# Optimization experiments

Hardware: AMD Instinct MI355X
Metric: run time of the kernel (lower is better)

Reference implementation:

```python
"""Hybrid decoder trunk: DEPTH post-norm (DeepNorm) layers of a parallel-branch gated mixer.

Each layer:
  1. one combined input projection of the residual stream x (B,S,D) gives q/k/v columns for
     three causal token mixers plus three per-channel gate vectors:
       A differential attention (4 heads, two softmax maps per head, learned lambda,
         per-head RMSNorm, T5 relative bias),
       B stick-breaking attention (8 heads, sigmoid breaks in log space, strictly causal,
         no positional encoding),
       C dilated sliding-window attention (3 head groups x 4 heads, (window, dilation) =
         (128,1),(512,4),(2048,16), keys gathered by stride, group outputs of the same head slot
         combined by their softmax denominators, T5 relative bias);
     each branch is projected to D_MODEL, merged as sum_i sigmoid(gate_i) * branch_i, then one
     output projection; x <- LayerNorm(alpha * x + mixer(x)).
  2. squared-ReLU MLP plus gated per-layer input embedding:
     x <- LayerNorm(alpha * x + MLP(x) + sigmoid(x W_g) * (p[i] W_p)).
Inputs: x (BATCH, SEQ, D_MODEL), p (DEPTH, BATCH, SEQ, 256), stacked per-layer weights, one
relative-bias table (32, 16) shared by all layers. Output: (BATCH, SEQ, D_MODEL).
"""
import math
import jax, jax.numpy as jnp
from jax import lax
import numpy as np

D_MODEL = 1024
BATCH = 8
SEQ = 4096
DEPTH = 4

DA_HEADS = 4
DA_QK_DIM = 64
DA_V_DIM = 2 * DA_QK_DIM
SB_HEADS = 8
SB_DIM = 64
DIL_PAIRS = ((128, 1), (512, 4), (2048, 16))
DIL_GROUPS = len(DIL_PAIRS)
DIL_HEADS_PER_GROUP = 4
DIL_HEADS = DIL_GROUPS * DIL_HEADS_PER_GROUP
DIL_DIM = 128

N_BRANCHES = 3
Q_BLOCK = 128
D_FF = 4 * D_MODEL
PLE_DIM = 256
REL_BUCKETS = 32
REL_MAX_DIST = 2048
BIAS_HEADS = DA_HEADS + DIL_HEADS
DEEPNORM_ALPHA = (2 * DEPTH) ** 0.25
DEEPNORM_BETA = (8 * DEPTH) ** -0.25
LN_EPS = 1e-5
RMS_EPS = 1e-5

IN_SIZES = (
    DA_HEADS * 2 * DA_QK_DIM, DA_HEADS * 2 * DA_QK_DIM, DA_HEADS * DA_V_DIM,
    SB_HEADS * SB_DIM, SB_HEADS * SB_DIM, SB_HEADS * SB_DIM,
    DIL_HEADS * DIL_DIM, DIL_HEADS * DIL_DIM, DIL_HEADS * DIL_DIM,
    N_BRANCHES * D_MODEL,
)
VALUE_SLOTS = (2, 5, 8)
IN_COLS = sum(IN_SIZES)
DA_OUT = DA_HEADS * DA_V_DIM
SB_OUT = SB_HEADS * SB_DIM
DIL_OUT = DIL_HEADS_PER_GROUP * DIL_DIM


def _split_points():
    return [int(c) for c in np.cumsum(IN_SIZES)[:-1]]


def layer_norm(x, g, b):
    xf = x.astype(jnp.float32)
    mu = xf.mean(-1, keepdims=True)
    var = jnp.square(xf - mu).mean(-1, keepdims=True)
    return ((xf - mu) * lax.rsqrt(var + LN_EPS) * g + b).astype(x.dtype)


def rel_bucket(dist):
    """T5 causal bucket of a non-negative query-minus-key distance (int32)."""
    max_exact = REL_BUCKETS // 2
    d = jnp.maximum(dist, 0)
    log_ratio = jnp.log(jnp.maximum(d, 1).astype(jnp.float32) / max_exact) / math.log(REL_MAX_DIST / max_exact)
    large = max_exact + (log_ratio * (REL_BUCKETS - max_exact)).astype(jnp.int32)
    return jnp.where(d < max_exact, d, jnp.minimum(large, REL_BUCKETS - 1))


def diff_attention(q, k, v, lam, norm_g, bias_table, lam_init):
    """q,k: (B,S,H,2,dqk); v: (B,S,H,dv); bias_table (REL_BUCKETS,H). Returns (B,S,H*dv)."""
    B, S, H, _, d = q.shape
    nblk = S // Q_BLOCK
    scale = d ** -0.5
    q = q.transpose(0, 2, 3, 1, 4)
    k = k.transpose(0, 2, 3, 1, 4)
    vt = v.transpose(0, 2, 1, 3)
    qb = q.reshape(B, H, 2, nblk, Q_BLOCK, d).transpose(3, 0, 1, 2, 4, 5)
    k_pos = jnp.arange(S)

    def block(args):
        qi, i = args
        q_pos = i * Q_BLOCK + jnp.arange(Q_BLOCK)
        rel = q_pos[:, None] - k_pos[None, :]
        bias = bias_table[rel_bucket(rel)].transpose(2, 0, 1).astype(jnp.float32)
        logits = jnp.einsum('bhmqd,bhmkd->bhmqk', qi, k).astype(jnp.float32) * scale
        logits = jnp.where(rel >= 0, logits + bias[None, :, None], -jnp.inf)
        prob = jax.nn.softmax(logits, axis=-1)
        w = prob[:, :, 0] - lam * prob[:, :, 1]
        return jnp.einsum('bhqk,bhkd->bhqd', w.astype(vt.dtype), vt)

    o = lax.map(block, (qb, jnp.arange(nblk)))
    o = o.transpose(1, 0, 3, 2, 4).reshape(B, S, H, -1).astype(jnp.float32)
    o = o * lax.rsqrt(jnp.mean(jnp.square(o), axis=-1, keepdims=True) + RMS_EPS) * norm_g
    o = o * (1.0 - lam_init)
    return o.reshape(B, S, -1).astype(v.dtype)


def stick_breaking_attention(q, k, v):
    """q,k,v: (B,S,H,d). A[t,s] = sig(z_ts) prod_{s<j<t} (1 - sig(z_tj)), s < t. Returns (B,S,H*d)."""
    B, S, H, d = q.shape
    nblk = S // Q_BLOCK
    scale = d ** -0.5
    qb = q.reshape(B, nblk, Q_BLOCK, H, d).transpose(1, 0, 3, 2, 4)
    kt = k.transpose(0, 2, 1, 3)
    vt = v.transpose(0, 2, 1, 3)
    k_pos = jnp.arange(S)

    def block(args):
        qi, i = args
        q_pos = i * Q_BLOCK + jnp.arange(Q_BLOCK)
        before = k_pos[None, :] < q_pos[:, None]
        z = jnp.einsum('bhqd,bhkd->bhqk', qi, kt).astype(jnp.float32) * scale
        log_keep = jnp.where(before, jax.nn.log_sigmoid(-z), 0.0)
        later = lax.cumsum(log_keep, axis=3, reverse=True) - log_keep
        a = jnp.where(before, jnp.exp(jax.nn.log_sigmoid(z) + later), 0.0)
        return jnp.einsum('bhqk,bhkd->bhqd', a.astype(vt.dtype), vt)

    o = lax.map(block, (qb, jnp.arange(nblk)))
    return o.transpose(1, 0, 3, 2, 4).reshape(B, S, H * d)


def dilated_group(q, k, v, bias_table, window, dilation):
    """Causal dilated window for one head group. q,k,v: (B,S,Hg,dh).
    Query t reads t, t-d, ..., t-window. Returns output (B,S,Hg,dh) and log-denominator (B,S,Hg)."""
    B, S, H, dh = q.shape
    n = window // dilation
    L = -(-S // dilation)
    Lp = -(-L // n) * n
    nb = Lp // n

    def to_strided(a):
        a = jnp.pad(a, ((0, 0), (0, Lp * dilation - S), (0, 0), (0, 0)))
        a = a.reshape(B, Lp, dilation, H, dh).transpose(0, 2, 3, 1, 4)
        return a.reshape(B, dilation, H, nb, n, dh)

    def with_prev(a):
        prev = jnp.pad(a, ((0, 0), (0, 0), (0, 0), (1, 0), (0, 0), (0, 0)))[:, :, :, :-1]
        return jnp.concatenate([prev, a], axis=4)

    qs = to_strided(q)
    kb = with_prev(to_strided(k))
    vb = with_prev(to_strided(v))
    steps = jnp.arange(n)[:, None] + n - jnp.arange(2 * n)[None, :]
    valid_local = (steps >= 0) & (steps <= n)
    no_prev = (jnp.arange(nb)[:, None, None] == 0) & (jnp.arange(2 * n)[None, None, :] < n)
    valid = valid_local[None] & ~no_prev
    bias = bias_table[rel_bucket(steps * dilation)].transpose(2, 0, 1).astype(jnp.float32)
    logits = jnp.einsum('brhcqd,brhckd->brhcqk', qs, kb).astype(jnp.float32) * dh ** -0.5
    logits = jnp.where(valid, logits + bias[None, None, :, None], -jnp.inf)
    lse = jax.nn.logsumexp(logits, axis=-1)
    prob = jnp.exp(logits - lse[..., None])
    o = jnp.einsum('brhcqk,brhckd->brhcqd', prob.astype(vb.dtype), vb)
    o = o.reshape(B, dilation, H, Lp, dh).transpose(0, 3, 1, 2, 4).reshape(B, Lp * dilation, H, dh)[:, :S]
    lse = lse.reshape(B, dilation, H, Lp).transpose(0, 3, 1, 2).reshape(B, Lp * dilation, H)[:, :S]
    return o, lse


def dilated_attention(q, k, v, bias_table):
    """q,k,v: (B,S,G,Hg,dh); bias_table (REL_BUCKETS, G*Hg). Group outputs of the same head slot
    are combined with weights proportional to their softmax denominators. Returns (B,S,Hg*dh)."""
    B, S = q.shape[:2]
    outs, lses = [], []
    for g, (window, dilation) in enumerate(DIL_PAIRS):
        cols = bias_table[:, g * DIL_HEADS_PER_GROUP:(g + 1) * DIL_HEADS_PER_GROUP]
        o, lse = dilated_group(q[:, :, g], k[:, :, g], v[:, :, g], cols, window, dilation)
        outs.append(o)
        lses.append(lse)
    wts = jax.nn.softmax(jnp.stack(lses, axis=0), axis=0)
    o = wts[0][..., None] * outs[0] + wts[1][..., None] * outs[1] + wts[2][..., None] * outs[2]
    return o.reshape(B, S, -1).astype(q.dtype)


def mixer(x, w_in, da_lambda, da_norm, w_branch_da, w_branch_sb, w_branch_dil, w_out, rel_bias, lam_init):
    B, S, D = x.shape
    proj = x @ w_in
    (da_q, da_k, da_v, sb_q, sb_k, sb_v, dl_q, dl_k, dl_v, gates) = jnp.split(proj, _split_points(), axis=-1)
    lam_f = da_lambda.astype(jnp.float32)
    lam = jnp.exp(jnp.sum(lam_f[0] * lam_f[1])) - jnp.exp(jnp.sum(lam_f[2] * lam_f[3])) + lam_init
    o_da = diff_attention(da_q.reshape(B, S, DA_HEADS, 2, DA_QK_DIM),
                          da_k.reshape(B, S, DA_HEADS, 2, DA_QK_DIM),
                          da_v.reshape(B, S, DA_HEADS, DA_V_DIM),
                          lam, da_norm, rel_bias[:, :DA_HEADS], lam_init)
    o_sb = stick_breaking_attention(sb_q.reshape(B, S, SB_HEADS, SB_DIM),
                                    sb_k.reshape(B, S, SB_HEADS, SB_DIM),
                                    sb_v.reshape(B, S, SB_HEADS, SB_DIM))
    dil_shape = (B, S, DIL_GROUPS, DIL_HEADS_PER_GROUP, DIL_DIM)
    o_dl = dilated_attention(dl_q.reshape(dil_shape), dl_k.reshape(dil_shape), dl_v.reshape(dil_shape),
                             rel_bias[:, DA_HEADS:])
    g = jax.nn.sigmoid(gates).reshape(B, S, N_BRANCHES, D)
    merged = (g[:, :, 0] * (o_da @ w_branch_da) + g[:, :, 1] * (o_sb @ w_branch_sb)
              + g[:, :, 2] * (o_dl @ w_branch_dil))
    return merged @ w_out


def setup_inputs(seed: int = 0) -> dict:
    key = jax.random.key(seed)
    ks = jax.random.split(key, 20)
    f32 = jnp.float32
    nrm = lambda k, shape, s: jax.random.normal(k, shape, f32) * s
    col_scale = jnp.concatenate([jnp.full((s,), DEEPNORM_BETA if idx in VALUE_SLOTS else 1.0, f32)
                                 for idx, s in enumerate(IN_SIZES)])
    return {
        "x": nrm(ks[0], (BATCH, SEQ, D_MODEL), 1.0),
        "p": nrm(ks[1], (DEPTH, BATCH, SEQ, PLE_DIM), 1.0),
        "w_in": nrm(ks[2], (DEPTH, D_MODEL, IN_COLS), D_MODEL ** -0.5) * col_scale,
        "da_lambda": nrm(ks[3], (DEPTH, 4, DA_QK_DIM), 0.1),
        "da_norm": 1.0 + nrm(ks[4], (DEPTH, DA_V_DIM), 0.02),
        "w_branch_da": nrm(ks[5], (DEPTH, DA_OUT, D_MODEL), DA_OUT ** -0.5),
        "w_branch_sb": nrm(ks[6], (DEPTH, SB_OUT, D_MODEL), SB_OUT ** -0.5),
        "w_branch_dil": nrm(ks[7], (DEPTH, DIL_OUT, D_MODEL), DIL_OUT ** -0.5),
        "w_out": nrm(ks[8], (DEPTH, D_MODEL, D_MODEL), D_MODEL ** -0.5 * DEEPNORM_BETA),
        "ln1_g": 1.0 + nrm(ks[9], (DEPTH, D_MODEL), 0.02),
        "ln1_b": nrm(ks[10], (DEPTH, D_MODEL), 0.02),
        "w_up": nrm(ks[11], (DEPTH, D_MODEL, D_FF), D_MODEL ** -0.5),
        "w_down": nrm(ks[12], (DEPTH, D_FF, D_MODEL), D_FF ** -0.5 * DEEPNORM_BETA),
        "w_ple_gate": nrm(ks[13], (DEPTH, D_MODEL, D_MODEL), D_MODEL ** -0.5),
        "w_ple": nrm(ks[14], (DEPTH, PLE_DIM, D_MODEL), PLE_DIM ** -0.5 * DEEPNORM_BETA),
        "ln2_g": 1.0 + nrm(ks[15], (DEPTH, D_MODEL), 0.02),
        "ln2_b": nrm(ks[16], (DEPTH, D_MODEL), 0.02),
        "rel_bias": nrm(ks[17], (REL_BUCKETS, BIAS_HEADS), 0.3),
    }


def reference(x, p, w_in, da_lambda, da_norm, w_branch_da, w_branch_sb, w_branch_dil, w_out,
              ln1_g, ln1_b, w_up, w_down, w_ple_gate, w_ple, ln2_g, ln2_b, rel_bias):
    for i in range(DEPTH):
        lam_init = 0.8 - 0.6 * math.exp(-0.3 * i)
        m = mixer(x, w_in[i], da_lambda[i], da_norm[i], w_branch_da[i], w_branch_sb[i],
                  w_branch_dil[i], w_out[i], rel_bias, lam_init)
        x = layer_norm(DEEPNORM_ALPHA * x + m, ln1_g[i], ln1_b[i])
        hid = jax.nn.relu(x @ w_up[i])
        c = jnp.square(hid) @ w_down[i]
        ple = jax.nn.sigmoid(x @ w_ple_gate[i]) * (p[i] @ w_ple[i])
        x = layer_norm(DEEPNORM_ALPHA * x + c + ple, ln2_g[i], ln2_b[i])
    return x
```

## Files before the change

### kernel.hip

```cpp
#include <hip/hip_runtime.h>
#include <hip/hip_cooperative_groups.h>
#include <cstdio>
#include <cstdint>
#include <cmath>
namespace cg = cooperative_groups;
namespace pg8 {
#define PG8_LAS __attribute__((address_space(3)))
typedef unsigned short bf16_t;
typedef short bf16x8 __attribute__((ext_vector_type(8)));
typedef float f32x4 __attribute__((ext_vector_type(4)));
typedef unsigned u32x4 __attribute__((ext_vector_type(4)));
constexpr int BM = 256, BK = 64, HALF = 128, HTB = HALF * BK * 2  , STAGE_BYTES = 8 * HTB, NXCD = 8, WGM = 8;

__host__ __device__ __forceinline__ int lds_byte(int r, int c) { const int st = (r >> 4) * 2 + (c >> 5), rr = r & 15, cc = c & 31, ob = rr * 64 + cc * 2; return st * 1024 + (ob ^ (((ob >> 9) & 1) << 5)); }
__host__ __device__ __forceinline__ void stage_rc(int b, int& R, int& C) { const int st = b / 1024, sb = b % 1024, swz = sb ^ (((sb >> 9) & 1) << 5); R = (st >> 1) * 16 + swz / 64; C = (st & 1) * 32 + (swz % 64) / 2; }
__host__ __device__ __forceinline__ int perm32(int rho) { const int n = rho >> 4, i = rho & 15; return 8 * (i >> 2) + 4 * n + (i & 3); }

struct Unit { int pm, pn; };
struct Gemm { const bf16_t* A; const bf16_t* Bt; int M, N, K; };

struct StaticOrder {
    int nM, nN, nwg, G, c;
    __host__ __device__ void init(int M, int N, int G_, int c_) { nM = M / BM; nN = N / BM; nwg = nM * nN; G = G_; c = c_; }
    __host__ __device__ bool next(int i, Unit& u) const {
        const long L = (long)i * G + c; if (L >= nwg) return false;
        int wgid = (int)L; { const int q = nwg / NXCD, r = nwg % NXCD, xcd = wgid % NXCD, off = wgid / NXCD; wgid = (xcd < r ? xcd * (q + 1) : r * (q + 1) + (xcd - r) * q) + off; }
        const int nig = WGM * nN, gid = wgid / nig, fm = gid * WGM, gsz = (nM - fm) < WGM ? (nM - fm) : WGM;
        u.pm = fm + ((wgid % nig) % gsz); u.pn = (wgid % nig) / gsz; return true;
    }
    __device__ __forceinline__ void a_ready(const Unit&) const {}
    __device__ __forceinline__ void done(const Unit&) const {}
};

__device__ __forceinline__ unsigned cvt_pk_bf16(float lo, float hi) { unsigned r; asm volatile("v_cvt_pk_bf16_f32 %0, %1, %2" : "=v"(r) : "v"(lo), "v"(hi)); return r; }
typedef float f32x2 __attribute__((ext_vector_type(2)));
typedef unsigned u32x2 __attribute__((ext_vector_type(2)));
__device__ __forceinline__ float fsigmoid(float x) { return __builtin_amdgcn_rcpf(1.0f + __expf(-x)); }

struct EpiB {
    static constexpr bool PERM = true, AFTER_DRAIN = false;
    int mode; bf16_t* QK; bf16_t* VT; bf16_t* GT; bf16_t* HID; int Mc;
    __device__ __forceinline__ void operator()(const f32x4 (&acc)[2][2][4][2], const Unit& u, int wr, int wc, int fr, int fq) const {
        const int row0 = u.pm * BM + wr * 64 + fr; const int cl = wc * 32 + 8 * fq; const int pn = u.pn;
        int kind, dt;
        if (mode == 1) { kind = 3; dt = pn; }
        else if (pn < 12) { const int s = pn >> 1, o = pn & 1;
            if (s == 2) { kind = 1; dt = o; } else if (s == 5) { kind = 1; dt = 2 + o; } else { kind = 0; dt = (s < 2 ? s * 2 : (s - 1) * 2) + o; } }
        else if (pn < 24) { kind = 0; dt = 8 + (pn - 12); }
        else if (pn < 30) { kind = 1; dt = 4 + (pn - 24); }
        else { kind = 2; dt = pn - 30; }
        if (kind == 1) {
            const int ld = dt < 6 ? 0 : (dt < 8 ? 2 : 4);
#pragma unroll
            for (int ai = 0; ai < 2; ++ai)
#pragma unroll
                for (int m = 0; m < 4; ++m) {
                    const int t = row0 + ai * HALF + m * 16; const int s = t & 4095;
                    const int pt = (t & ~4095) + (s & ((1 << ld) - 1)) * (4096 >> ld) + (s >> ld);
#pragma unroll
                    for (int bj = 0; bj < 2; ++bj)
#pragma unroll
                        for (int n = 0; n < 2; ++n) { const f32x4 v = acc[ai][bj][m][n];
                            bf16_t* p = VT + (size_t)(dt * 256 + bj * HALF + cl + 4 * n) * Mc + pt;
                            const unsigned w0 = cvt_pk_bf16(v[0], v[1]), w1 = cvt_pk_bf16(v[2], v[3]);
                            p[0] = (bf16_t)(w0 & 0xffffu); p[(size_t)Mc] = (bf16_t)(w0 >> 16); p[2 * (size_t)Mc] = (bf16_t)(w1 & 0xffffu); p[3 * (size_t)Mc] = (bf16_t)(w1 >> 16); }
                }
            return;
        }
        bf16_t* base; int ldc;
        if (kind == 0) { base = QK; ldc = 5120; } else if (kind == 2) { base = GT; ldc = 3072; } else { base = HID; ldc = 4096; }
        base += dt * 256 + cl;
#pragma unroll
        for (int ai = 0; ai < 2; ++ai)
#pragma unroll
            for (int m = 0; m < 4; ++m) { bf16_t* rowp = base + (size_t)(row0 + ai * HALF + m * 16) * ldc;
#pragma unroll
                for (int bj = 0; bj < 2; ++bj) { f32x4 v0 = acc[ai][bj][m][0], v1 = acc[ai][bj][m][1];
                    if (kind == 2) {
#pragma unroll
                        for (int e = 0; e < 4; ++e) { v0[e] = fsigmoid(v0[e]); v1[e] = fsigmoid(v1[e]); } }
                    else if (kind == 3) {
#pragma unroll
                        for (int e = 0; e < 4; ++e) { const float a = fmaxf(v0[e], 0.f), b = fmaxf(v1[e], 0.f); v0[e] = a * a; v1[e] = b * b; } }
                    u32x4 w; w.x = cvt_pk_bf16(v0[0], v0[1]); w.y = cvt_pk_bf16(v0[2], v0[3]); w.z = cvt_pk_bf16(v1[0], v1[1]); w.w = cvt_pk_bf16(v1[2], v1[3]);
                    *(u32x4*)(rowp + bj * HALF) = w; } }
    }
};

struct EpiF {
    static constexpr bool PERM = false, AFTER_DRAIN = false;
    int mode; float* F; const float* X; float* Y; const bf16_t* GT; bf16_t* OB; int gofs; int rowoff; float alpha;
    __device__ __forceinline__ void operator()(const f32x4 (&acc)[2][2][4][2], const Unit& u, int wr, int wc, int fr, int fq) const {
        const int row0 = u.pm * BM + wr * 64 + fr; const int col0 = u.pn * BM + wc * 32 + 4 * fq;
#pragma unroll
        for (int ai = 0; ai < 2; ++ai)
#pragma unroll
            for (int m = 0; m < 4; ++m) { const int row = row0 + ai * HALF + m * 16;
#pragma unroll
                for (int bj = 0; bj < 2; ++bj)
#pragma unroll
                    for (int n = 0; n < 2; ++n) { const int col = col0 + bj * HALF + n * 16; const f32x4 v = acc[ai][bj][m][n];
                        const size_t o = (size_t)row * 1024 + col;
                        if (mode <= 2) {
                            const u32x2 gw = *(const u32x2*)(GT + (size_t)row * 3072 + gofs + col);
                            f32x4 g; g[0] = __uint_as_float(gw.x << 16); g[1] = __uint_as_float(gw.x & 0xffff0000u); g[2] = __uint_as_float(gw.y << 16); g[3] = __uint_as_float(gw.y & 0xffff0000u);
                            f32x4 r = g * v;
                            if (mode >= 1) r += *(const f32x4*)(F + o);
                            if (mode <= 1) *(f32x4*)(F + o) = r;
                            else { u32x2 w; w.x = cvt_pk_bf16(r[0], r[1]); w.y = cvt_pk_bf16(r[2], r[3]); *(u32x2*)(OB + o) = w; }
                        } else if (mode == 3) {
                            const size_t og = o + (size_t)rowoff * 1024;
                            *(f32x4*)(Y + og) = *(const f32x4*)(X + og) * alpha + v;
                        } else if (mode == 4) {
                            f32x4 r; r[0] = fsigmoid(v[0]); r[1] = fsigmoid(v[1]); r[2] = fsigmoid(v[2]); r[3] = fsigmoid(v[3]);
                            *(f32x4*)(F + o) = r;
                        } else if (mode == 5) {
                            *(f32x4*)(Y + o) = *(const f32x4*)(Y + o) * alpha + *(const f32x4*)(F + o) * v;
                        } else {
                            *(f32x4*)(Y + o) = *(const f32x4*)(Y + o) + v;
                        }
                    }
                asm volatile("" ::: "memory"); }
    }
};
template <class Epi, class Sched, bool ALIGN_EPI = false, bool SP2 = false>
__device__ __forceinline__ void gemm_phase(PG8_LAS unsigned char* lds, const Gemm g, const Sched& S, const Epi& E, const int tid_in) {
    const int tid = tid_in, wid = __builtin_amdgcn_readfirstlane(tid >> 6), lane = tid & 63, wr = wid >> 2, wc = wid & 3, fr = lane & 15, fq = lane >> 4;
    const int K = g.K, nt = K / BK;
    unsigned voffA[2], voffB[2];
#pragma unroll
    for (int i = 0; i < 2; ++i) { int R, C; stage_rc(tid * 16 + i * 8192, R, C); const int Rb = Epi::PERM ? ((R & ~31) + perm32(R & 31)) : R;
        voffA[i] = (unsigned)(R * K + C) * 2u; voffB[i] = (unsigned)(Rb * K + C) * 2u; }
    const size_t kstep = (size_t)(BK * 2);
    const size_t hstep = (size_t)HALF * K * 2;
    const size_t tstep = 2 * hstep;
    const unsigned ldsw = (unsigned)wid * 1024u;
    const int aoff = lds_byte(wr * 64 + fr, fq * 8), boff = lds_byte(wc * 32 + fr, fq * 8);
#define PG8_SA(b, h) (((b) * 2 + (h)) * HTB)
#define PG8_SB(b, h) ((4 + (b) * 2 + (h)) * HTB)
#define PG8_STAGE(bufoff, gbase, voff) do { _Pragma("unroll") for (int _i = 0; _i < 2; ++_i) \
        __builtin_amdgcn_global_load_lds((const unsigned*)((const char*)(gbase) + (voff)[_i]), (PG8_LAS unsigned*)(lds + (bufoff) + ldsw + _i * 8192), 16, 0, 0); } while (0)
#define PG8_LDA(dst, b, h) do { _Pragma("unroll") for (int m = 0; m < 4; ++m) _Pragma("unroll") for (int k = 0; k < 2; ++k) dst[m][k] = *(const PG8_LAS bf16x8*)(lds + PG8_SA(b, h) + aoff + m * 2048 + k * 1024); } while (0)
#define PG8_LDB(dst, b, h) do { _Pragma("unroll") for (int n = 0; n < 2; ++n) _Pragma("unroll") for (int k = 0; k < 2; ++k) dst[n][k] = *(const PG8_LAS bf16x8*)(lds + PG8_SB(b, h) + boff + n * 2048 + k * 1024); } while (0)
#define PG8_MMA(ai, bj, At, Bt) do { __builtin_amdgcn_s_setprio(1); _Pragma("unroll") for (int m = 0; m < 4; ++m) _Pragma("unroll") for (int n = 0; n < 2; ++n) _Pragma("unroll") for (int k = 0; k < 2; ++k) \
        acc[ai][bj][m][n] = __builtin_amdgcn_mfma_f32_16x16x32_bf16(Bt[n][k], At[m][k], acc[ai][bj][m][n], 0, 0, 0); __builtin_amdgcn_s_setprio(0); } while (0)
#define PG8_WAIT_V(n) asm volatile("s_waitcnt vmcnt(" #n ")" ::: "memory")
#define PG8_WAIT_L(n) asm volatile("s_waitcnt lgkmcnt(" #n ")" ::: "memory")
#define PG8_BAR __builtin_amdgcn_s_barrier()
#define PG8_SCHED __builtin_amdgcn_sched_barrier(0)
    Unit cur, nxt; int ui = 0;
    if (!S.next(0, cur)) return;
    f32x4 acc[2][2][4][2];
#pragma unroll
    for (int a = 0; a < 2; ++a)
#pragma unroll
        for (int b = 0; b < 2; ++b)
#pragma unroll
            for (int m = 0; m < 4; ++m)
#pragma unroll
                for (int n = 0; n < 2; ++n) acc[a][b][m][n] = (f32x4){0.f, 0.f, 0.f, 0.f};
    bf16x8 At[4][2], B0[2][2], B1[2][2];
    const char* cA = (const char*)g.A + (size_t)cur.pm * tstep; const char* cB = (const char*)g.Bt + (size_t)cur.pn * tstep;
    S.a_ready(cur);
    if constexpr (SP2) {
        PG8_STAGE(PG8_SB(0, 0), cB, voffB); PG8_STAGE(PG8_SB(0, 1), cB + hstep, voffB); PG8_STAGE(PG8_SA(0, 0), cA, voffA); PG8_STAGE(PG8_SA(0, 1), cA + hstep, voffA);
        if (wr == 1) PG8_BAR;
        PG8_WAIT_V(2); PG8_BAR;
        PG8_STAGE(PG8_SB(1, 0), cB + kstep, voffB); PG8_STAGE(PG8_SA(1, 0), cA + kstep, voffA); PG8_STAGE(PG8_SB(1, 1), cB + hstep + kstep, voffB);
        PG8_WAIT_V(6); PG8_BAR;
    } else {
        PG8_STAGE(PG8_SB(0, 0), cB, voffB); PG8_STAGE(PG8_SA(0, 0), cA, voffA); PG8_STAGE(PG8_SB(0, 1), cB + hstep, voffB); PG8_STAGE(PG8_SA(0, 1), cA + hstep, voffA);
        if (wr == 1) PG8_BAR;
        PG8_WAIT_V(4); PG8_BAR;
        PG8_STAGE(PG8_SB(1, 0), cB + kstep, voffB); PG8_STAGE(PG8_SA(1, 0), cA + kstep, voffA); PG8_STAGE(PG8_SB(1, 1), cB + hstep + kstep, voffB);
        PG8_WAIT_V(6); PG8_BAR;
    }
    for (;;) {
        const bool has_next = S.next(ui + 1, nxt);
        const char* nA = has_next ? (const char*)g.A + (size_t)nxt.pm * tstep : cA; const char* nB = has_next ? (const char*)g.Bt + (size_t)nxt.pn * tstep : cB;
        for (int t = 0; t < nt; t += 2) {
            const bool last = (t == nt - 2);
            const char* a1 = cA + (size_t)(t + 1) * kstep;
            const char* a2 = last ? nA : cA + (size_t)(t + 2) * kstep; const char* b2 = last ? nB : cB + (size_t)(t + 2) * kstep;
            const char* a3 = a2 + kstep; const char* b3 = b2 + kstep;
            if (last && has_next) S.a_ready(nxt);
            if constexpr (SP2) {
            PG8_LDB(B0, 0, 0); PG8_LDB(B1, 0, 1); PG8_SCHED; PG8_LDA(At, 0, 0); PG8_STAGE(PG8_SA(1, 1), a1 + hstep, voffA);
            PG8_WAIT_V(8); PG8_WAIT_L(0); PG8_BAR; PG8_MMA(0, 0, At, B0); PG8_MMA(0, 1, At, B1); PG8_BAR; PG8_SCHED;
            PG8_LDA(At, 0, 1); PG8_STAGE(PG8_SB(0, 0), b2, voffB); PG8_STAGE(PG8_SB(0, 1), b2 + hstep, voffB); PG8_STAGE(PG8_SA(0, 0), a2, voffA);
            PG8_WAIT_V(8); PG8_WAIT_L(0); PG8_BAR; PG8_MMA(1, 0, At, B0); PG8_MMA(1, 1, At, B1); PG8_BAR; PG8_SCHED;
            PG8_LDB(B0, 1, 0); PG8_LDB(B1, 1, 1); PG8_SCHED; PG8_LDA(At, 1, 0); PG8_STAGE(PG8_SA(0, 1), a2 + hstep, voffA);
            PG8_WAIT_V(8); PG8_WAIT_L(0); PG8_BAR; PG8_MMA(0, 0, At, B0); PG8_MMA(0, 1, At, B1); PG8_BAR; PG8_SCHED;
            PG8_LDA(At, 1, 1); PG8_STAGE(PG8_SB(1, 0), b3, voffB); PG8_STAGE(PG8_SB(1, 1), b3 + hstep, voffB); PG8_STAGE(PG8_SA(1, 0), a3, voffA);
            PG8_WAIT_V(8); PG8_WAIT_L(0); PG8_BAR; PG8_MMA(1, 0, At, B0); PG8_MMA(1, 1, At, B1); PG8_BAR; PG8_SCHED;
            } else {
            PG8_LDB(B0, 0, 0); PG8_SCHED; PG8_LDA(At, 0, 0); PG8_STAGE(PG8_SA(1, 1), a1 + hstep, voffA);
            PG8_WAIT_L(8); PG8_BAR; PG8_WAIT_L(0); PG8_MMA(0, 0, At, B0); PG8_BAR; PG8_SCHED;
            PG8_LDB(B1, 0, 1); PG8_STAGE(PG8_SB(0, 0), b2, voffB);
            PG8_BAR; PG8_WAIT_L(0); PG8_MMA(0, 1, At, B1); PG8_BAR;
            PG8_LDA(At, 0, 1); PG8_STAGE(PG8_SA(0, 0), a2, voffA);
            PG8_BAR; PG8_WAIT_L(0); PG8_MMA(1, 0, At, B0); PG8_BAR; PG8_SCHED;
            PG8_STAGE(PG8_SB(0, 1), b2 + hstep, voffB);
            PG8_WAIT_V(6); PG8_BAR; PG8_MMA(1, 1, At, B1); PG8_BAR;
            PG8_LDB(B0, 1, 0); PG8_SCHED; PG8_LDA(At, 1, 0); PG8_STAGE(PG8_SA(0, 1), a2 + hstep, voffA);
            PG8_WAIT_L(8); PG8_BAR; PG8_WAIT_L(0); PG8_MMA(0, 0, At, B0); PG8_BAR; PG8_SCHED;
            PG8_LDB(B1, 1, 1); PG8_STAGE(PG8_SB(1, 0), b3, voffB);
            PG8_BAR; PG8_WAIT_L(0); PG8_MMA(0, 1, At, B1); PG8_BAR;
            PG8_LDA(At, 1, 1); PG8_STAGE(PG8_SA(1, 0), a3, voffA);
            PG8_BAR; PG8_WAIT_L(0); PG8_MMA(1, 0, At, B0); PG8_BAR; PG8_SCHED;
            PG8_STAGE(PG8_SB(1, 1), b3 + hstep, voffB);
            PG8_WAIT_V(6); PG8_BAR; PG8_MMA(1, 1, At, B1); PG8_BAR;
            }
        }
        if constexpr (ALIGN_EPI) { if (wr == 0) PG8_BAR; }
        if constexpr (!Epi::AFTER_DRAIN) { E(acc, cur, wr, wc, fr, fq); S.done(cur); }
        if (!has_next) break;
#pragma unroll
        for (int a = 0; a < 2; ++a)
#pragma unroll
            for (int b = 0; b < 2; ++b)
#pragma unroll
                for (int m = 0; m < 4; ++m)
#pragma unroll
                    for (int n = 0; n < 2; ++n) acc[a][b][m][n] = (f32x4){0.f, 0.f, 0.f, 0.f};
        cur = nxt; cA = nA; cB = nB; ++ui;
        if constexpr (ALIGN_EPI) { if (wr == 1) PG8_BAR; }
    }
    PG8_WAIT_V(0);
    if constexpr (!ALIGN_EPI) { if (wr == 0) PG8_BAR; }
    PG8_BAR;
    if constexpr (Epi::AFTER_DRAIN) { E.fused(acc, cur, wr, wc, fr, fq, lds, wid, lane); S.done(cur); }
#undef PG8_SA
#undef PG8_SB
#undef PG8_STAGE
#undef PG8_LDA
#undef PG8_LDB
#undef PG8_MMA
#undef PG8_WAIT_V
#undef PG8_WAIT_L
#undef PG8_BAR
#undef PG8_SCHED
}
}
namespace att {
#define LAS __attribute__((address_space(3)))
typedef unsigned short bf16_t;
typedef short bf16x8 __attribute__((ext_vector_type(8)));
typedef float f32x16 __attribute__((ext_vector_type(16)));
typedef float f32x4 __attribute__((ext_vector_type(4)));
typedef unsigned u32x4 __attribute__((ext_vector_type(4)));
typedef unsigned u32x2 __attribute__((ext_vector_type(2)));
constexpr float LOG2E = 1.4426950408889634f;
constexpr float NEG = -1.0e30f;
constexpr int LDQK = 5120;
__device__ __forceinline__ f32x16 mfma(bf16x8 a, bf16x8 b, f32x16 c) { return __builtin_amdgcn_mfma_f32_32x32x16_bf16(a, b, c, 0, 0, 0); }
__device__ __forceinline__ bf16x8 ld16(const bf16_t* p) { return *(const bf16x8*)p; }
__device__ __forceinline__ unsigned cvtpk(float lo, float hi) { typedef float f2 __attribute__((ext_vector_type(2))); typedef __bf16 b2 __attribute__((ext_vector_type(2))); f2 v = {lo, hi}; b2 b = __builtin_convertvector(v, b2); return __builtin_bit_cast(unsigned, b); }
__device__ __forceinline__ bf16x8 pack8(float a0, float a1, float a2, float a3, float a4, float a5, float a6, float a7) {
    u32x4 w; w.x = cvtpk(a0, a1); w.y = cvtpk(a2, a3); w.z = cvtpk(a4, a5); w.w = cvtpk(a6, a7); return __builtin_bit_cast(bf16x8, w); }
__device__ __forceinline__ float ex2(float x) { return __builtin_amdgcn_exp2f(x); }
__device__ __forceinline__ float lg2(float x) { return __builtin_amdgcn_logf(x); }
__device__ __forceinline__ int kperm(int m) { return ((m >> 4) << 4) | (((m >> 2) & 1) << 3) | (((m >> 3) & 1) << 2) | (m & 3); }
__device__ __forceinline__ int rel_bucket(int d) { if (d < 16) return d; const float lr = logf((float)d / 16.0f) / 4.852030263919617f; const int large = 16 + (int)(lr * 16.0f); return large < 31 ? large : 31; }
__device__ __forceinline__ float xchg32(float x, int hi) { const auto rr = __builtin_amdgcn_permlane32_swap(__float_as_uint(x), __float_as_uint(x), false, false); return __uint_as_float(hi ? rr[0] : rr[1]); }
#define KL(r, hi) (16 * ((r) >> 3) + 8 * (hi) + ((r) & 7))

#ifndef FAST1
#define FAST1 1
#endif
#ifndef FAST2
#define FAST2 1
#endif
constexpr int KROW = 272, VROW = 144, KBUF = 64 * KROW, VBUF = 128 * VROW;
__device__ __forceinline__ void attnA_unit(LAS unsigned char* lds, const bf16_t* QK, const bf16_t* VT, bf16_t* ODA, int Mc, int b, int h, int p,
                                           const float* lam4, const float* normg, const float* relb, float lam_init, int tid, int wave, int lane) {
    LAS float* tbl = (LAS float*)lds;
    LAS unsigned char* Kb = lds + 16640; LAS unsigned char* Vb = lds + 16640 + 2 * KBUF;
    asm volatile("" : "+v"(tid), "+v"(lane));
    LAS float* red = (LAS float*)(lds + 129024);
    __syncthreads();
    for (int d = tid; d < 4096 + 32; d += 512) tbl[d] = d < 32 ? 0.f : relb[rel_bucket(d - 32) * 16 + h] * LOG2E;
    if (tid < 128) red[tid] = lam4[(tid & 63) + 2 * (tid & 64)] * lam4[64 + (tid & 63) + 2 * (tid & 64)];
    const int hi = lane >> 5, ql = lane & 31;
    const int sb = (wave < 4) ? (4 * p + wave) : (4 * (31 - p) + 3 - (wave - 4));
    const int qpos = sb * 32 + ql;
    const size_t tokbase = (size_t)b * 4096;
    const float SC = 0.125f * LOG2E;
    const int NT = 64 - 2 * p;
    const bf16_t* qrow = QK + (tokbase + qpos) * LDQK + h * 128 + hi * 8;
    bf16x8 qf[2][4];
#pragma unroll
    for (int mp = 0; mp < 2; ++mp)
#pragma unroll
        for (int st = 0; st < 4; ++st) qf[mp][st] = ld16(qrow + mp * 64 + st * 16);
    const bf16_t* kg = QK + (tokbase + (tid >> 4)) * LDQK + 512 + h * 128 + (tid & 15) * 8;
    const int kl_off = (tid >> 4) * KROW + (tid & 15) * 16;
    const bf16_t* vg = VT + (size_t)(h * 128 + (tid >> 3)) * Mc + tokbase + (tid & 7) * 8;
    const int vl_off = (tid >> 3) * VROW + (tid & 7) * 16;
    const int ka_off = kperm(ql) * KROW + hi * 16, va_off = ql * VROW + hi * 16;
    bf16x8 kp0, kp1, vp0, vp1;
    kp0 = ld16(kg); kp1 = ld16(kg + (size_t)32 * LDQK);
    *(LAS bf16x8*)(Kb + kl_off) = kp0; *(LAS bf16x8*)(Kb + kl_off + 32 * KROW) = kp1;
    __syncthreads();
    float mx[2] = {NEG, NEG}, sm[2] = {0.f, 0.f};
    for (int jt = 0; jt < NT; ++jt) {
        const LAS unsigned char* kb = Kb + (jt & 1) * KBUF;
        const bool more = jt + 1 < NT;
        if (more) { const bf16_t* g2 = kg + (size_t)(64 * (jt + 1)) * LDQK; kp0 = ld16(g2); kp1 = ld16(g2 + (size_t)32 * LDQK); }
        if (2 * jt <= sb) {
#pragma unroll
            for (int hf = 0; hf < 2; ++hf) {
                const LAS unsigned char* kr = kb + ka_off + hf * 32 * KROW;
                const int dbase = qpos - (2 * jt + hf) * 32 - 8 * hi;
                const LAS float* tp = tbl + (dbase + 32 - 23);
                f32x16 S[2];
#pragma unroll
                for (int mp = 0; mp < 2; ++mp) { f32x16 s = {0.f, 0.f, 0.f, 0.f, 0.f, 0.f, 0.f, 0.f, 0.f, 0.f, 0.f, 0.f, 0.f, 0.f, 0.f, 0.f};
#pragma unroll
                    for (int st = 0; st < 4; ++st) s = mfma(*(const LAS bf16x8*)(kr + mp * 128 + st * 32), qf[mp][st], s);
                    S[mp] = s; }
                float mt0 = NEG, mt1 = NEG;
#pragma unroll
                for (int r = 0; r < 16; ++r) { const int c = (r & 7) + 16 * (r >> 3); const float bb = tp[23 - c]; const bool ok = c <= dbase;
                    const float v0 = ok ? S[0][r] * SC + bb : NEG, v1 = ok ? S[1][r] * SC + bb : NEG; S[0][r] = v0; S[1][r] = v1; mt0 = fmaxf(mt0, v0); mt1 = fmaxf(mt1, v1); }
                const float mn0 = fmaxf(mx[0], mt0), mn1 = fmaxf(mx[1], mt1); float a0 = 0.f, a1 = 0.f;
#pragma unroll
                for (int r = 0; r < 16; ++r) { a0 += ex2(S[0][r] - mn0); a1 += ex2(S[1][r] - mn1); }
                sm[0] = sm[0] * ex2(mx[0] - mn0) + a0; mx[0] = mn0; sm[1] = sm[1] * ex2(mx[1] - mn1) + a1; mx[1] = mn1;
            }
        }
        if (more) { LAS unsigned char* kn = Kb + ((jt + 1) & 1) * KBUF; *(LAS bf16x8*)(kn + kl_off) = kp0; *(LAS bf16x8*)(kn + kl_off + 32 * KROW) = kp1; }
        __syncthreads();
    }
    float Mf[2], iL[2];
#pragma unroll
    for (int mp = 0; mp < 2; ++mp) { const float mo = xchg32(mx[mp], hi), so = xchg32(sm[mp], hi); const float M = fmaxf(mx[mp], mo);
        const float L = sm[mp] * ex2(mx[mp] - M) + so * ex2(mo - M); Mf[mp] = M; iL[mp] = 1.0f / L; }
    float s0 = 0.f, s1 = 0.f;
#pragma unroll 8
    for (int i = 0; i < 64; ++i) { s0 += red[i]; s1 += red[64 + i]; }
    const float lam = expf(s0) - expf(s1) + lam_init;
    const float c0 = iL[0], c1 = lam * iL[1];
    f32x16 O[4];
#pragma unroll
    for (int k = 0; k < 4; ++k) O[k] = (f32x16){0.f, 0.f, 0.f, 0.f, 0.f, 0.f, 0.f, 0.f, 0.f, 0.f, 0.f, 0.f, 0.f, 0.f, 0.f, 0.f};
    kp0 = ld16(kg); kp1 = ld16(kg + (size_t)32 * LDQK); vp0 = ld16(vg); vp1 = ld16(vg + (size_t)64 * Mc);
    *(LAS bf16x8*)(Kb + kl_off) = kp0; *(LAS bf16x8*)(Kb + kl_off + 32 * KROW) = kp1;
    *(LAS bf16x8*)(Vb + vl_off) = vp0; *(LAS bf16x8*)(Vb + vl_off + 64 * VROW) = vp1;
    __syncthreads();
    for (int jt = 0; jt < NT; ++jt) {
        const LAS unsigned char* kb = Kb + (jt & 1) * KBUF; const LAS unsigned char* vb = Vb + (jt & 1) * VBUF;
        const bool more = jt + 1 < NT;
        if (more) { const bf16_t* g2 = kg + (size_t)(64 * (jt + 1)) * LDQK; kp0 = ld16(g2); kp1 = ld16(g2 + (size_t)32 * LDQK);
                    const bf16_t* g3 = vg + 64 * (jt + 1); vp0 = ld16(g3); vp1 = ld16(g3 + (size_t)64 * Mc); }
        if (2 * jt <= sb) {
#pragma unroll
            for (int hf = 0; hf < 2; ++hf) {
                const LAS unsigned char* kr = kb + ka_off + hf * 32 * KROW;
                const int dbase = qpos - (2 * jt + hf) * 32 - 8 * hi;
                const LAS float* tp = tbl + (dbase + 32 - 23);
                f32x16 s0v = {0.f, 0.f, 0.f, 0.f, 0.f, 0.f, 0.f, 0.f, 0.f, 0.f, 0.f, 0.f, 0.f, 0.f, 0.f, 0.f}, s1v = s0v;
#pragma unroll
                for (int st = 0; st < 4; ++st) { s0v = mfma(*(const LAS bf16x8*)(kr + st * 32), qf[0][st], s0v); s1v = mfma(*(const LAS bf16x8*)(kr + 128 + st * 32), qf[1][st], s1v); }
                float w[16];
#pragma unroll
                for (int r = 0; r < 16; ++r) { const int c = (r & 7) + 16 * (r >> 3); const float bb = tp[23 - c];
                    const float e0 = ex2(s0v[r] * SC + (bb - Mf[0])), e1 = ex2(s1v[r] * SC + (bb - Mf[1]));
                    w[r] = c <= dbase ? (e0 * c0 - e1 * c1) : 0.f; }
                const bf16x8 pb0 = pack8(w[0], w[1], w[2], w[3], w[4], w[5], w[6], w[7]), pb1 = pack8(w[8], w[9], w[10], w[11], w[12], w[13], w[14], w[15]);
                const LAS unsigned char* vr = vb + va_off + hf * 64;
#pragma unroll
                for (int k = 0; k < 4; ++k) { O[k] = mfma(*(const LAS bf16x8*)(vr + k * 32 * VROW), pb0, O[k]); O[k] = mfma(*(const LAS bf16x8*)(vr + k * 32 * VROW + 32), pb1, O[k]); }
            }
        }
        if (more) { LAS unsigned char* kn = Kb + ((jt + 1) & 1) * KBUF; LAS unsigned char* vn = Vb + ((jt + 1) & 1) * VBUF;
            *(LAS bf16x8*)(kn + kl_off) = kp0; *(LAS bf16x8*)(kn + kl_off + 32 * KROW) = kp1; *(LAS bf16x8*)(vn + vl_off) = vp0; *(LAS bf16x8*)(vn + vl_off + 64 * VROW) = vp1; }
        __syncthreads();
    }
    float ss = 0.f;
#pragma unroll
    for (int k = 0; k < 4; ++k)
#pragma unroll
        for (int r = 0; r < 16; ++r) ss += O[k][r] * O[k][r];
    ss += xchg32(ss, hi);
    const float rs = (1.0f / sqrtf(ss * (1.0f / 128.0f) + 1e-5f)) * (1.0f - lam_init);
    bf16_t* orow = ODA + (tokbase + qpos) * 512 + h * 128 + 4 * hi;
#pragma unroll
    for (int k = 0; k < 4; ++k)
#pragma unroll
        for (int rr = 0; rr < 4; ++rr) { const int dv = 32 * k + 8 * rr; const f32x4 g = *(const f32x4*)(normg + dv + 4 * hi);
            u32x2 o; o.x = cvtpk(O[k][4 * rr] * rs * g[0], O[k][4 * rr + 1] * rs * g[1]); o.y = cvtpk(O[k][4 * rr + 2] * rs * g[2], O[k][4 * rr + 3] * rs * g[3]);
            *(u32x2*)(orow + dv) = o; }
}

__device__ __forceinline__ void attnB_unit(const bf16_t* QK, const bf16_t* VT, bf16_t* OSB, int Mc, int b, int h, int qb, int wave, int lane) {
    asm volatile("" : "+v"(lane));
    const int hi = lane >> 5, ql = lane & 31;
    const int sb = qb * 8 + wave; const int qpos = sb * 32 + ql;
    const size_t tokbase = (size_t)b * 4096;
    const float SC = 0.125f * LOG2E;
    const bf16_t* qrow = QK + (tokbase + qpos) * LDQK + 1024 + h * 64 + hi * 8;
    bf16x8 qf[4];
#pragma unroll
    for (int st = 0; st < 4; ++st) qf[st] = ld16(qrow + st * 16);
    const bf16_t* kbase = QK + (tokbase + kperm(ql)) * LDQK + 1536 + h * 64 + hi * 8;
    const bf16_t* vbase = VT + (size_t)(512 + h * 64 + ql) * Mc + tokbase + 8 * hi;
    f32x16 O[2];
#pragma unroll
    for (int k = 0; k < 2; ++k) O[k] = (f32x16){0.f, 0.f, 0.f, 0.f, 0.f, 0.f, 0.f, 0.f, 0.f, 0.f, 0.f, 0.f, 0.f, 0.f, 0.f, 0.f};
    float carry = 0.f;
    for (int j = sb; j >= 0; --j) {
        const bf16_t* kr = kbase + (size_t)(j * 32) * LDQK;
        f32x16 s = {0.f, 0.f, 0.f, 0.f, 0.f, 0.f, 0.f, 0.f, 0.f, 0.f, 0.f, 0.f, 0.f, 0.f, 0.f, 0.f};
#pragma unroll
        for (int st = 0; st < 4; ++st) s = mfma(ld16(kr + st * 16), qf[st], s);
        const int dbase = qpos - j * 32 - 8 * hi;
        float lk[16], zz[16];
#pragma unroll
        for (int r = 0; r < 16; ++r) { const int d = dbase - (r & 7) - 16 * (r >> 3); const float z2 = s[r] * SC;
            const float sp = fmaxf(z2, 0.f) + lg2(1.0f + ex2(-fabsf(z2)));
            lk[r] = d > 0 ? -sp : 0.f; zz[r] = d > 0 ? z2 : NEG; }
        float sf[16]; float T0 = 0.f, T1 = 0.f;
#pragma unroll
        for (int r = 7; r >= 0; --r) { sf[r] = T0; T0 += lk[r]; }
#pragma unroll
        for (int r = 15; r >= 8; --r) { sf[r] = T1; T1 += lk[r]; }
        const float P0 = xchg32(T0, hi), P1 = xchg32(T1, hi);
        const float add0 = carry + (hi == 0 ? (P0 + T1 + P1) : (P1 + T1));
        const float add1 = carry + (hi == 0 ? P1 : 0.f);
        float a[16];
#pragma unroll
        for (int r = 0; r < 16; ++r) a[r] = ex2(zz[r] + lk[r] + sf[r] + (r < 8 ? add0 : add1));
        const bf16x8 pb0 = pack8(a[0], a[1], a[2], a[3], a[4], a[5], a[6], a[7]), pb1 = pack8(a[8], a[9], a[10], a[11], a[12], a[13], a[14], a[15]);
        const bf16_t* vr = vbase + j * 32;
#pragma unroll
        for (int k = 0; k < 2; ++k) { O[k] = mfma(ld16(vr + (size_t)(k * 32) * Mc), pb0, O[k]); O[k] = mfma(ld16(vr + (size_t)(k * 32) * Mc + 16), pb1, O[k]); }
        carry += (T0 + T1) + (P0 + P1);
        if (__all(carry < -160.0f)) break;
    }
    bf16_t* orow = OSB + (tokbase + qpos) * 512 + h * 64 + 4 * hi;
#pragma unroll
    for (int k = 0; k < 2; ++k)
#pragma unroll
        for (int rr = 0; rr < 4; ++rr) { u32x2 o; o.x = cvtpk(O[k][4 * rr], O[k][4 * rr + 1]); o.y = cvtpk(O[k][4 * rr + 2], O[k][4 * rr + 3]); *(u32x2*)(orow + 32 * k + 8 * rr) = o; }
}

__device__ __forceinline__ void attnC_unit(LAS float* tblC, const bf16_t* QK, const bf16_t* VT, float* SCR, float* LSE, bf16_t* ODL, int Mc, int b, int hh, int R,
                                           const float* relb, int tid, int wave, int lane) {
    asm volatile("" : "+v"(tid), "+v"(lane));
    __syncthreads();
    for (int i = tid; i < 3 * 129; i += 512) { const int g = i / 129, j = i - g * 129; tblC[g * 132 + j] = relb[rel_bucket(j << (2 * g)) * 16 + 4 + g * 4 + hh] * LOG2E; }
    __syncthreads();
    const int hi = lane >> 5, ql = lane & 31;
    const size_t tokbase = (size_t)b * 4096;
    const float SC = 0.08838834764831845f * LOG2E;
#pragma unroll 1
    for (int g = 0; g < 3; ++g) {
        const int ld = 2 * g, nmb = 16 >> ld;
#pragma unroll 1
        for (int tt = 0; tt < 2; ++tt) {
            const int t = wave * 2 + tt; const int res = t / nmb, mb = t - res * nmb;
            const int m0 = R * (512 >> ld) + 32 * mb;
            const int token = ((m0 + ql) << ld) + res;
            const bf16_t* qrow = QK + (tokbase + token) * LDQK + 2048 + g * 512 + hh * 128 + hi * 8;
            bf16x8 qf[8];
#pragma unroll
            for (int st = 0; st < 8; ++st) qf[st] = ld16(qrow + st * 16);
            f32x16 O[4];
#pragma unroll
            for (int k = 0; k < 4; ++k) O[k] = (f32x16){0.f, 0.f, 0.f, 0.f, 0.f, 0.f, 0.f, 0.f, 0.f, 0.f, 0.f, 0.f, 0.f, 0.f, 0.f, 0.f};
            const bf16_t* kbase = QK + (tokbase + res) * LDQK + 3584 + g * 512 + hh * 128 + hi * 8;
            const bf16_t* vbase = VT + (size_t)(1024 + g * 512 + hh * 128 + ql) * Mc + tokbase + res * (4096 >> ld) + 8 * hi;
            const LAS float* tg = tblC + g * 132;
            float M = NEG, Ll = 0.f;
            const int jt0 = m0 >= 128 ? 0 : ((128 - m0) >> 5);
#pragma unroll 1
            for (int jt = jt0; jt < 5; ++jt) {
                const int mt0 = m0 - 128 + 32 * jt;
                const bf16_t* kr = kbase + ((size_t)(mt0 + kperm(ql)) << ld) * LDQK;
                f32x16 s = {0.f, 0.f, 0.f, 0.f, 0.f, 0.f, 0.f, 0.f, 0.f, 0.f, 0.f, 0.f, 0.f, 0.f, 0.f, 0.f};
#pragma unroll
                for (int st = 0; st < 8; ++st) s = mfma(ld16(kr + st * 16), qf[st], s);
                const int jb = 128 - 32 * jt + ql - 8 * hi;
                float mt = NEG;
#pragma unroll
                for (int r = 0; r < 16; ++r) { const int jd = jb - ((r & 7) + 16 * (r >> 3));
                    const bool ok = (jd >= 0) && (jd <= 128);
                    const float v = ok ? s[r] * SC + tg[jd < 0 ? 0 : (jd > 128 ? 128 : jd)] : NEG; s[r] = v; mt = fmaxf(mt, v); }
                mt = fmaxf(mt, xchg32(mt, hi));
                const float mn = fmaxf(M, mt), al = ex2(M - mn); M = mn;
                float a = 0.f;
#pragma unroll
                for (int r = 0; r < 16; ++r) { const float e = ex2(s[r] - mn); s[r] = e; a += e; }
                Ll = Ll * al + a;
#pragma unroll
                for (int k = 0; k < 4; ++k)
#pragma unroll
                    for (int r = 0; r < 16; ++r) O[k][r] *= al;
                const bf16x8 pb0 = pack8(s[0], s[1], s[2], s[3], s[4], s[5], s[6], s[7]), pb1 = pack8(s[8], s[9], s[10], s[11], s[12], s[13], s[14], s[15]);
                const bf16_t* vr = vbase + mt0;
#pragma unroll
                for (int k = 0; k < 4; ++k) { O[k] = mfma(ld16(vr + (size_t)(k * 32) * Mc), pb0, O[k]); O[k] = mfma(ld16(vr + (size_t)(k * 32) * Mc + 16), pb1, O[k]); }
            }
            const float L = Ll + xchg32(Ll, hi);
            { const float iL = 1.0f / L;
#pragma unroll
              for (int k = 0; k < 4; ++k)
#pragma unroll
                for (int r = 0; r < 16; ++r) O[k][r] *= iL; }
            float lse = M + lg2(L);
            float* srow = SCR + (tokbase + token) * 512 + hh * 128 + 4 * hi;
            float* lp = LSE + (tokbase + token) * 4 + hh;
            if (g > 0) {
                const float lo = *lp; const float mxl = fmaxf(lo, lse);
                const float ea = ex2(lo - mxl), eb = ex2(lse - mxl); const float inv = 1.0f / (ea + eb);
                const float wa = ea * inv, wb = eb * inv; lse = mxl + lg2(ea + eb);
#pragma unroll
                for (int k = 0; k < 4; ++k)
#pragma unroll
                    for (int rr = 0; rr < 4; ++rr) { const f32x4 old = *(const f32x4*)(srow + 32 * k + 8 * rr);
#pragma unroll
                        for (int e = 0; e < 4; ++e) O[k][4 * rr + e] = wa * old[e] + wb * O[k][4 * rr + e]; }
            }
            if (g < 2) {
#pragma unroll
                for (int k = 0; k < 4; ++k)
#pragma unroll
                    for (int rr = 0; rr < 4; ++rr) *(f32x4*)(srow + 32 * k + 8 * rr) = (f32x4){O[k][4 * rr], O[k][4 * rr + 1], O[k][4 * rr + 2], O[k][4 * rr + 3]};
                if (hi == 0) *lp = lse;
            } else {
                bf16_t* orow = ODL + (tokbase + token) * 512 + hh * 128 + 4 * hi;
#pragma unroll
                for (int k = 0; k < 4; ++k)
#pragma unroll
                    for (int rr = 0; rr < 4; ++rr) { u32x2 o; o.x = cvtpk(O[k][4 * rr], O[k][4 * rr + 1]); o.y = cvtpk(O[k][4 * rr + 2], O[k][4 * rr + 3]); *(u32x2*)(orow + 32 * k + 8 * rr) = o; }
            }
        }
        if (g < 2) __syncthreads();
    }
}
}
constexpr int MTOK = 32768, DM = 1024, DFF = 4096, NPROJ = 10752, MC = 16384, NLAYER = 4;
constexpr size_t MiB = 1u << 20;
constexpr size_t WS_WIN = 1 * MiB, WS_WBR = 22 * MiB, WS_WOUT = 25 * MiB, WS_WUP = 27 * MiB, WS_WDOWN = 35 * MiB, WS_WG = 43 * MiB, WS_WP = 45 * MiB;
constexpr size_t WS_PB = 46 * MiB, WS_XB = 62 * MiB, WS_QK = 126 * MiB, WS_VT = 286 * MiB, WS_GT = 366 * MiB, WS_HID = 126 * MiB;
constexpr size_t WS_ODA = 462 * MiB, WS_OSB = 478 * MiB, WS_ODL = 494 * MiB, WS_SCR = 510 * MiB, WS_LSE = 542 * MiB, WS_MF = 543 * MiB, WS_MRG = 607 * MiB, WS_TMP = 462 * MiB, WS_END = 639 * MiB;
constexpr int LDS_BYTES = 143360;
constexpr float ALPHA = 1.681792830507429f;
typedef unsigned short bf16;
typedef unsigned v4u __attribute__((ext_vector_type(4)));
typedef float f32x4 __attribute__((ext_vector_type(4)));
__device__ __forceinline__ unsigned pk2(float lo, float hi) { return pg8::cvt_pk_bf16(lo, hi); }
__device__ __forceinline__ float wave_sum(float v, int lane) {
#pragma unroll
    for (int o = 1; o < 64; o <<= 1) v += __int_as_float(__builtin_amdgcn_ds_bpermute((lane ^ o) << 2, __float_as_int(v)));
    return v; }
__device__ __forceinline__ void transpose_item(const float* W, int K, int N, bf16* WT, LAS float* scr, int item, int lane) {
    const int nblk = N / 32, kb = item / nblk, nb = item - kb * nblk, k0 = 64 * kb, n0 = 32 * nb;
#pragma unroll 8
    for (int i = 0; i < 32; ++i) { const int kk = 2 * i + (lane >> 5); scr[kk * 33 + (lane & 31)] = W[(size_t)(k0 + kk) * N + n0 + (lane & 31)]; }
    asm volatile("s_waitcnt lgkmcnt(0)" ::: "memory");
    const int c = lane & 7;
#pragma unroll
    for (int j = 0; j < 4; ++j) { const int n = (lane >> 3) + 8 * j; const LAS float* s = scr + (8 * c) * 33 + n;
        v4u o; o.x = pk2(s[0 * 33], s[1 * 33]); o.y = pk2(s[2 * 33], s[3 * 33]); o.z = pk2(s[4 * 33], s[5 * 33]); o.w = pk2(s[6 * 33], s[7 * 33]);
        *(v4u*)(WT + (size_t)(n0 + n) * K + k0 + 8 * c) = o; }
    asm volatile("s_waitcnt lgkmcnt(0)" ::: "memory");
}
#define XB_TMO      128
#define XB_XCNT(j)  (256  + 64 * (j))
#define XB_XSUB(j)  (1280 + 64 * (j))
#define XB_XGEN(j)  (2304 + 64 * (j))
#define XB_TOP      3328
#define XB_TOPGEN   3392
#define XCD_BAR_WORDS 3456
#define XB_SPIN_CAP (1u << 18)

__device__ __forceinline__ unsigned xb_ld(unsigned* p)              { return __hip_atomic_load(p, __ATOMIC_RELAXED, __HIP_MEMORY_SCOPE_AGENT); }
__device__ __forceinline__ unsigned xb_add(unsigned* p, unsigned v) { return __hip_atomic_fetch_add(p, v, __ATOMIC_RELAXED, __HIP_MEMORY_SCOPE_AGENT); }
__device__ __forceinline__ unsigned xb_xcc_id() { return (unsigned)__builtin_amdgcn_s_getreg((3 << 11) | 20) & 0xFu; }
#define XB_SPIN(cond, bar) do { unsigned _sp = 0; while (cond) { __builtin_amdgcn_s_sleep(1); \
    if ((++_sp & 255u) == 0u) { if (xb_ld(&(bar)[XB_TMO])) break; if (_sp > XB_SPIN_CAP) { atomicAdd(&(bar)[XB_TMO], 1u); break; } } } } while (0)

struct XcdBarrier {
    unsigned* bar; unsigned x;
    volatile LAS unsigned* st;
};

__device__ __forceinline__ XcdBarrier xcd_barrier_post(unsigned* bar, volatile LAS unsigned* st) {
    XcdBarrier b; b.bar = bar; b.x = xb_xcc_id(); b.st = st;
    if (threadIdx.x == 0) (void)xb_add(&bar[XB_XCNT(b.x)], 1u);
    return b;
}
__device__ __forceinline__ void xcd_barrier_complete(unsigned* bar, unsigned x, unsigned& nloc, unsigned& nx) {
    const unsigned G = gridDim.x * gridDim.y * gridDim.z;
    unsigned sum, cnt, mine, sp = 0u;
    for (;;) {
        sum = 0u; cnt = 0u; mine = 0u;
#pragma unroll
        for (unsigned j = 0; j < 16; ++j) { const unsigned c = xb_ld(&bar[XB_XCNT(j)]); sum += c; cnt += (c > 0u) ? 1u : 0u; mine = (j == x) ? c : mine; }
        if (sum == G) break;
        __builtin_amdgcn_s_sleep(1);
        if ((++sp & 255u) == 0u) { if (xb_ld(&bar[XB_TMO])) break; if (sp > XB_SPIN_CAP) { atomicAdd(&bar[XB_TMO], 1u); break; } }
    }
    nloc = mine > 0u ? mine : 1u; nx = cnt > 0u ? cnt : 1u;
}

__device__ __forceinline__ void xcd_barrier(const XcdBarrier& b) {
    asm volatile("s_waitcnt vmcnt(0)" ::: "memory");
    __syncthreads();
    if (threadIdx.x == 0) {
        unsigned* bar = b.bar;
        __builtin_amdgcn_s_waitcnt(0);
        unsigned nloc = b.st[0], nx = b.st[1];
        if (nloc == 0u) { xcd_barrier_complete(bar, b.x, nloc, nx); b.st[0] = nloc; b.st[1] = nx; }
        const unsigned old = xb_add(&bar[XB_XSUB(b.x)], 1u);
        const unsigned gen = old / nloc;
        if (old + 1u == (gen + 1u) * nloc) {
            __builtin_amdgcn_fence(__ATOMIC_RELEASE, "agent");
            asm volatile("s_waitcnt vmcnt(0)" ::: "memory");
            const unsigned og = xb_add(&bar[XB_TOP], 1u);
            const unsigned tg = og / nx;
            if (og + 1u == (tg + 1u) * nx) xb_add(&bar[XB_TOPGEN], 1u);
            else XB_SPIN(xb_ld(&bar[XB_TOPGEN]) == tg, bar);
            __builtin_amdgcn_fence(__ATOMIC_ACQUIRE, "agent");
            xb_add(&bar[XB_XGEN(b.x)], 1u);
            asm volatile("s_waitcnt vmcnt(0)" ::: "memory");
        } else {
            XB_SPIN(xb_ld(&bar[XB_XGEN(b.x)]) == gen, bar);
            __builtin_amdgcn_fence(__ATOMIC_ACQUIRE, "agent");
            asm volatile("s_waitcnt vmcnt(0)" ::: "memory");
        }
    }
    __syncthreads();
}

struct Args { const float* in[18]; float* out; unsigned char* ws; };
constexpr int PTAB_OFF = 131072 + 4096;
__device__ __forceinline__ const float* ldptr(LAS unsigned char* lds, int i) {
    const unsigned long long v = ((LAS unsigned long long*)(lds + PTAB_OFF))[i];
    const unsigned lo = __builtin_amdgcn_readfirstlane((unsigned)v), hi = __builtin_amdgcn_readfirstlane((unsigned)(v >> 32));
    return (const float*)(((unsigned long long)hi << 32) | lo); }
__device__ __forceinline__ void convert_layer(unsigned char* ws, int layer, LAS unsigned char* lds, int gw, int NGW, int wave, int lane) {
    LAS float* scr = (LAS float*)(lds + wave * 16384);
    constexpr int I_IN = 16 * 336, I_BR = 8 * 32, I_O = 16 * 32, I_UP = 16 * 128, I_DN = 64 * 32, I_G = 16 * 32, I_P = 4 * 32;
    constexpr int NIT = I_IN + 3 * I_BR + I_O + I_UP + I_DN + I_G + I_P;
    for (int it = gw; it < NIT; it += NGW) {
        int r = it;
        if (r < I_IN) { transpose_item(ldptr(lds, 2) + (size_t)layer * 1024 * NPROJ, 1024, NPROJ, (bf16*)(ws + WS_WIN), scr, r, lane); continue; } r -= I_IN;
        if (r < 3 * I_BR) { const int br = r / I_BR; transpose_item(ldptr(lds, 5 + br) + (size_t)layer * 512 * 1024, 512, 1024, (bf16*)(ws + WS_WBR) + (size_t)br * 1024 * 512, scr, r - br * I_BR, lane); continue; } r -= 3 * I_BR;
        if (r < I_O) { transpose_item(ldptr(lds, 8) + (size_t)layer * 1024 * 1024, 1024, 1024, (bf16*)(ws + WS_WOUT), scr, r, lane); continue; } r -= I_O;
        if (r < I_UP) { transpose_item(ldptr(lds, 11) + (size_t)layer * 1024 * 4096, 1024, 4096, (bf16*)(ws + WS_WUP), scr, r, lane); continue; } r -= I_UP;
        if (r < I_DN) { transpose_item(ldptr(lds, 12) + (size_t)layer * 4096 * 1024, 4096, 1024, (bf16*)(ws + WS_WDOWN), scr, r, lane); continue; } r -= I_DN;
        if (r < I_G) { transpose_item(ldptr(lds, 13) + (size_t)layer * 1024 * 1024, 1024, 1024, (bf16*)(ws + WS_WG), scr, r, lane); continue; } r -= I_G;
        transpose_item(ldptr(lds, 14) + (size_t)layer * 256 * 1024, 256, 1024, (bf16*)(ws + WS_WP), scr, r, lane);
    }
    const float* ps = ldptr(lds, 1) + (size_t)layer * MTOK * 256; bf16* pd = (bf16*)(ws + WS_PB);
    for (size_t i = (size_t)gw * 64 + lane; i < (size_t)MTOK * 256 / 8; i += (size_t)NGW * 64) {
        const f32x4 u = *(const f32x4*)(ps + i * 8), v = *(const f32x4*)(ps + i * 8 + 4);
        v4u o; o.x = pk2(u[0], u[1]); o.y = pk2(u[2], u[3]); o.z = pk2(v[0], v[1]); o.w = pk2(v[2], v[3]); *(v4u*)(pd + i * 8) = o; }
}
__device__ __forceinline__ void ln_pass(float* Y, bf16* XB, const float* g, const float* bt, int gw, int NGW, int lane) {
    for (int m = gw; m < MTOK; m += NGW) {
        f32x4* yr = (f32x4*)(Y + (size_t)m * DM) + lane;
        f32x4 v[4]; float s = 0.f;
#pragma unroll
        for (int j = 0; j < 4; ++j) { v[j] = yr[64 * j]; s += (v[j][0] + v[j][1]) + (v[j][2] + v[j][3]); }
        const float mean = wave_sum(s, lane) * (1.f / DM); float s2 = 0.f;
#pragma unroll
        for (int j = 0; j < 4; ++j) { v[j] = v[j] - mean; s2 += (v[j][0] * v[j][0] + v[j][1] * v[j][1]) + (v[j][2] * v[j][2] + v[j][3] * v[j][3]); }
        const float rstd = 1.f / sqrtf(wave_sum(s2, lane) * (1.f / DM) + 1e-5f);
        unsigned long long* o8 = (unsigned long long*)(XB + (size_t)m * DM) + lane;
#pragma unroll
        for (int j = 0; j < 4; ++j) { const f32x4 gv = ((const f32x4*)g)[lane + 64 * j], bv = ((const f32x4*)bt)[lane + 64 * j];
            const f32x4 o = v[j] * rstd * gv + bv; yr[64 * j] = o;
            o8[64 * j] = (unsigned long long)pk2(o[0], o[1]) | ((unsigned long long)pk2(o[2], o[3]) << 32); }
    }
}

__global__ void __launch_bounds__(512, 2) mk_fwd(Args a) {
    extern __shared__ __attribute__((aligned(16))) unsigned char lds_raw[];
    LAS unsigned char* lds = (LAS unsigned char*)lds_raw;
    cg::grid_group grid = cg::this_grid();
    const int tid0 = threadIdx.x;
    const int G = gridDim.x, bid0 = blockIdx.x;
    const int NGW = G * 8;
    unsigned* const barw = (unsigned*)a.ws + 1024;
    if (bid0 == 0) for (int i = tid0; i < XCD_BAR_WORDS; i += 512) __hip_atomic_store(barw + i, 0u, __ATOMIC_RELAXED, __HIP_MEMORY_SCOPE_AGENT);
    volatile LAS unsigned* const bst = (volatile LAS unsigned*)(lds + PTAB_OFF + 256);
    if (tid0 < 2) bst[tid0] = 0u;
    if (tid0 == 0) { LAS unsigned long long* pt = (LAS unsigned long long*)(lds + PTAB_OFF);
#pragma unroll
        for (int i = 0; i < 18; ++i) pt[i] = (unsigned long long)a.in[i]; }
    __syncthreads();
    { const int lane = tid0 & 63, wave = __builtin_amdgcn_readfirstlane(tid0 >> 6), gw = bid0 * 8 + wave; unsigned char* ws = a.ws; bf16* XB = (bf16*)(ws + WS_XB);
      convert_layer(ws, 0, lds, gw, NGW, wave, lane);
      const float* xs = ldptr(lds, 0);
      for (size_t i = (size_t)gw * 64 + lane; i < (size_t)MTOK * DM / 8; i += (size_t)NGW * 64) {
          const f32x4 u = *(const f32x4*)(xs + i * 8), v = *(const f32x4*)(xs + i * 8 + 4);
          v4u o; o.x = pk2(u[0], u[1]); o.y = pk2(u[2], u[3]); o.z = pk2(v[0], v[1]); o.w = pk2(v[2], v[3]); *(v4u*)(XB + i * 8) = o; } }
    grid.sync();
    const XcdBarrier xbar = xcd_barrier_post(barw, bst);
#ifdef PROBE_ATT2
    int rep = 0;
#endif
    for (int step = 0; step < NLAYER * 18; ++step) {
        const int layer = step / 18, s = step - layer * 18;
        int tid = tid0; asm volatile("" : "+v"(tid));
        const int lane = tid & 63, wave = __builtin_amdgcn_readfirstlane(tid >> 6);
        int bid = bid0; asm volatile("" : "+s"(bid));
        const int gw = bid * 8 + wave;
        unsigned char* ws = a.ws; asm volatile("" : "+s"(ws));
        float* outp = a.out; asm volatile("" : "+s"(outp));
        bf16* XB = (bf16*)(ws + WS_XB);
        int kind = 3; bool sync = true;
        pg8::Gemm g{nullptr, nullptr, 0, 0, 0};
        pg8::EpiB EB{0, (bf16*)(ws + WS_QK), (bf16*)(ws + WS_VT), (bf16*)(ws + WS_GT), (bf16*)(ws + WS_HID), MC};
        pg8::EpiF EF{0, nullptr, nullptr, outp, (const bf16*)(ws + WS_GT), (bf16*)(ws + WS_MRG), 0, 0, ALPHA};
        int chunk = 0;
        if (s < 12) {
            chunk = s / 6; const int k = s - chunk * 6;
            if (k == 0) { kind = 0; g = pg8::Gemm{XB + (size_t)chunk * MC * DM, (const bf16*)(ws + WS_WIN), MC, NPROJ, DM}; EB.mode = 0; }
            else if (k == 1) { kind = 2; }
            else if (k <= 4) { kind = 1; const int br = k - 2; sync = (k == 4);
                g = pg8::Gemm{(const bf16*)(ws + WS_ODA + (size_t)br * 16 * MiB), (const bf16*)(ws + WS_WBR) + (size_t)br * 1024 * 512, MC, DM, 512};
                EF.mode = br; EF.F = (float*)(ws + WS_MF); EF.gofs = br * 1024; }
            else { kind = 1; sync = (chunk == 1);
                g = pg8::Gemm{(const bf16*)(ws + WS_MRG), (const bf16*)(ws + WS_WOUT), MC, DM, DM};
                EF.mode = 3; EF.X = (layer == 0) ? ldptr(lds, 0) : outp; EF.rowoff = chunk * MC; }
        } else if (s == 12) { kind = 3; }
        else if (s == 13) { kind = 0; sync = false; g = pg8::Gemm{XB, (const bf16*)(ws + WS_WUP), MTOK, DFF, DM}; EB.mode = 1; }
        else if (s == 14) { kind = 1; sync = false; g = pg8::Gemm{XB, (const bf16*)(ws + WS_WG), MTOK, DM, DM}; EF.mode = 4; EF.F = (float*)(ws + WS_TMP); }
        else if (s == 15) { kind = 1; g = pg8::Gemm{(const bf16*)(ws + WS_PB), (const bf16*)(ws + WS_WP), MTOK, DM, 256}; EF.mode = 5; EF.F = (float*)(ws + WS_TMP); }
        else if (s == 16) { kind = 1; g = pg8::Gemm{(const bf16*)(ws + WS_HID), (const bf16*)(ws + WS_WDOWN), MTOK, DM, DFF}; EF.mode = 6; }
        else { kind = 4; }

#ifndef NO_GEMMB
        if (kind == 0) { pg8::StaticOrder S; S.init(g.M, g.N, G, bid); pg8::gemm_phase<pg8::EpiB, pg8::StaticOrder, true, true>(lds, g, S, EB, tid); }
#else
        if (0) {}
#endif
#ifndef NO_GEMMF
        else if (kind == 1) { pg8::StaticOrder S; S.init(g.M, g.N, G, bid); pg8::gemm_phase<pg8::EpiF, pg8::StaticOrder, true, true>(lds, g, S, EF, tid); }
#endif
#ifndef NO_ATT
        else if (kind == 2) {
            const bf16* QK = (const bf16*)(ws + WS_QK); const bf16* VT = (const bf16*)(ws + WS_VT);
            const float lam_init = 0.8f - 0.6f * expf(-0.3f * (float)layer);
#ifndef NO_A
#ifdef PROBE_A2
            for (int rep = 0; rep < 2; ++rep)
#endif
            for (int u = bid; u < 256; u += G)
                att::attnA_unit(lds, QK, VT, (bf16*)(ws + WS_ODA), MC, u >> 6, (u >> 4) & 3, u & 15, ldptr(lds, 3) + layer * 256, ldptr(lds, 4) + layer * 128, ldptr(lds, 17), lam_init, tid, wave, lane);
#endif
#ifndef NO_C
            for (int u = bid; u < 128; u += G)
                att::attnC_unit((LAS float*)(lds + 126976), QK, VT, (float*)(ws + WS_SCR), (float*)(ws + WS_LSE), (bf16*)(ws + WS_ODL), MC, u >> 5, (u >> 3) & 3, u & 7, ldptr(lds, 17), tid, wave, lane);
#endif
#ifndef NO_B
            if (G > 128) { if (bid >= 128) for (int u = bid - 128; u < 512; u += G - 128) att::attnB_unit(QK, VT, (bf16*)(ws + WS_OSB), MC, u >> 7, (u >> 4) & 7, u & 15, wave, lane); }
            else for (int u = bid; u < 512; u += G) att::attnB_unit(QK, VT, (bf16*)(ws + WS_OSB), MC, u >> 7, (u >> 4) & 7, u & 15, wave, lane);
#endif
        }
#endif
        else if (kind == 3) { ln_pass(outp, XB, ldptr(lds, 9) + layer * DM, ldptr(lds, 10) + layer * DM, gw, NGW, lane); }
        else { ln_pass(outp, XB, ldptr(lds, 15) + layer * DM, ldptr(lds, 16) + layer * DM, gw, NGW, lane);
               if (layer + 1 < NLAYER) convert_layer(ws, layer + 1, lds, gw, NGW, wave, lane); }
#ifdef PROBE_ATT2
        if (kind == 2) { if (rep == 0) { rep = 1; --step; sync = false; } else rep = 0; }
#endif
        if (sync && step + 1 < NLAYER * 18) { xcd_barrier(xbar);
#ifdef PROBE_SYNC2
            xcd_barrier(xbar);
#endif
        }
    }
}

extern "C" void kernel_launch(void* const* d_in, const int* in_sizes, int n_in, void* d_out, int out_size, void* d_ws, size_t ws_size, hipStream_t stream) {
    static int grid = 0;
    if (grid == 0) {
        if (n_in != 18 || out_size != MTOK * DM || ws_size < WS_END) { fprintf(stderr, "kernel_launch: unexpected shapes (n_in %d out %d ws %zu)\n", n_in, out_size, ws_size); grid = -1; return; }
        int dev = 0, cus = 0, per_cu = 0;
        (void)hipGetDevice(&dev); (void)hipDeviceGetAttribute(&cus, hipDeviceAttributeMultiprocessorCount, dev);
        if (hipFuncSetAttribute((const void*)mk_fwd, hipFuncAttributeMaxDynamicSharedMemorySize, LDS_BYTES) != hipSuccess) { fprintf(stderr, "hipFuncSetAttribute failed\n"); grid = -1; return; }
        if (hipOccupancyMaxActiveBlocksPerMultiprocessor(&per_cu, (const void*)mk_fwd, 512, LDS_BYTES) != hipSuccess || per_cu < 1) { fprintf(stderr, "occupancy query says %d\n", per_cu); per_cu = 1; }
        (void)hipGetLastError();
        grid = cus;
    }
    if (grid < 0) return;
    Args a{};
    for (int i = 0; i < 18; ++i) a.in[i] = (const float*)d_in[i];
    a.out = (float*)d_out; a.ws = (unsigned char*)d_ws;
    void* args[] = {&a};
    hipError_t e = hipLaunchCooperativeKernel((const void*)mk_fwd, dim3(grid), dim3(512), args, LDS_BYTES, stream);
    if (e != hipSuccess) fprintf(stderr, "cooperative launch failed: %s (grid %d)\n", hipGetErrorString(e), grid);
}
```

Measured before the change: 12.37 ms.

## Split diff-attention query blocks across wave halves and tag pointers as global

The diff-attention unit is restructured so each 128-query block is one work unit, with the two wave halves each taking alternate 32-key sub-tiles. Partial softmax statistics are combined through LDS, and the unit count doubles to 512 with mirrored block pairing for load balance. The K/V prefetch loop is unrolled by two with explicit double buffers. Global pointers throughout the GEMM epilogues, LN, conversion and attention are cast to address space 1 so the compiler emits global rather than flat memory instructions. A PROBE_GEMM2 timing hook is also added. The aim is better attention parallelism and cheaper memory instructions, at the cost of extra LDS exchange and synchronisation.

After: 11.77 ms. 1.05x faster.

```diff
diff --git a/kernel.hip b/kernel.hip
--- a/kernel.hip
+++ b/kernel.hip
@@ -35,6 +35,7 @@
 __device__ __forceinline__ unsigned cvt_pk_bf16(float lo, float hi) { unsigned r; asm volatile("v_cvt_pk_bf16_f32 %0, %1, %2" : "=v"(r) : "v"(lo), "v"(hi)); return r; }
 typedef float f32x2 __attribute__((ext_vector_type(2)));
 typedef unsigned u32x2 __attribute__((ext_vector_type(2)));
+#define PGAS __attribute__((address_space(1)))
 __device__ __forceinline__ float fsigmoid(float x) { return __builtin_amdgcn_rcpf(1.0f + __expf(-x)); }
 
 struct EpiB {
@@ -61,7 +62,7 @@
                     for (int bj = 0; bj < 2; ++bj)
 #pragma unroll
                         for (int n = 0; n < 2; ++n) { const f32x4 v = acc[ai][bj][m][n];
-                            bf16_t* p = VT + (size_t)(dt * 256 + bj * HALF + cl + 4 * n) * Mc + pt;
+                            PGAS bf16_t* p = (PGAS bf16_t*)(VT + (size_t)(dt * 256 + bj * HALF + cl + 4 * n) * Mc + pt);
                             const unsigned w0 = cvt_pk_bf16(v[0], v[1]), w1 = cvt_pk_bf16(v[2], v[3]);
                             p[0] = (bf16_t)(w0 & 0xffffu); p[(size_t)Mc] = (bf16_t)(w0 >> 16); p[2 * (size_t)Mc] = (bf16_t)(w1 & 0xffffu); p[3 * (size_t)Mc] = (bf16_t)(w1 >> 16); }
                 }
@@ -83,7 +84,7 @@
 #pragma unroll
                         for (int e = 0; e < 4; ++e) { const float a = fmaxf(v0[e], 0.f), b = fmaxf(v1[e], 0.f); v0[e] = a * a; v1[e] = b * b; } }
                     u32x4 w; w.x = cvt_pk_bf16(v0[0], v0[1]); w.y = cvt_pk_bf16(v0[2], v0[3]); w.z = cvt_pk_bf16(v1[0], v1[1]); w.w = cvt_pk_bf16(v1[2], v1[3]);
-                    *(u32x4*)(rowp + bj * HALF) = w; } }
+                    *(PGAS u32x4*)(rowp + bj * HALF) = w; } }
     }
 };
 
@@ -102,22 +103,22 @@
                     for (int n = 0; n < 2; ++n) { const int col = col0 + bj * HALF + n * 16; const f32x4 v = acc[ai][bj][m][n];
                         const size_t o = (size_t)row * 1024 + col;
                         if (mode <= 2) {
-                            const u32x2 gw = *(const u32x2*)(GT + (size_t)row * 3072 + gofs + col);
+                            const u32x2 gw = *(const PGAS u32x2*)(GT + (size_t)row * 3072 + gofs + col);
                             f32x4 g; g[0] = __uint_as_float(gw.x << 16); g[1] = __uint_as_float(gw.x & 0xffff0000u); g[2] = __uint_as_float(gw.y << 16); g[3] = __uint_as_float(gw.y & 0xffff0000u);
                             f32x4 r = g * v;
-                            if (mode >= 1) r += *(const f32x4*)(F + o);
-                            if (mode <= 1) *(f32x4*)(F + o) = r;
-                            else { u32x2 w; w.x = cvt_pk_bf16(r[0], r[1]); w.y = cvt_pk_bf16(r[2], r[3]); *(u32x2*)(OB + o) = w; }
+                            if (mode >= 1) r += *(const PGAS f32x4*)(F + o);
+                            if (mode <= 1) *(PGAS f32x4*)(F + o) = r;
+                            else { u32x2 w; w.x = cvt_pk_bf16(r[0], r[1]); w.y = cvt_pk_bf16(r[2], r[3]); *(PGAS u32x2*)(OB + o) = w; }
                         } else if (mode == 3) {
                             const size_t og = o + (size_t)rowoff * 1024;
-                            *(f32x4*)(Y + og) = *(const f32x4*)(X + og) * alpha + v;
+                            *(PGAS f32x4*)(Y + og) = *(const PGAS f32x4*)(X + og) * alpha + v;
                         } else if (mode == 4) {
                             f32x4 r; r[0] = fsigmoid(v[0]); r[1] = fsigmoid(v[1]); r[2] = fsigmoid(v[2]); r[3] = fsigmoid(v[3]);
-                            *(f32x4*)(F + o) = r;
+                            *(PGAS f32x4*)(F + o) = r;
                         } else if (mode == 5) {
-                            *(f32x4*)(Y + o) = *(const f32x4*)(Y + o) * alpha + *(const f32x4*)(F + o) * v;
+                            *(PGAS f32x4*)(Y + o) = *(const PGAS f32x4*)(Y + o) * alpha + *(const PGAS f32x4*)(F + o) * v;
                         } else {
-                            *(f32x4*)(Y + o) = *(const f32x4*)(Y + o) + v;
+                            *(PGAS f32x4*)(Y + o) = *(const PGAS f32x4*)(Y + o) + v;
                         }
                     }
                 asm volatile("" ::: "memory"); }
@@ -254,7 +255,8 @@
 constexpr float NEG = -1.0e30f;
 constexpr int LDQK = 5120;
 __device__ __forceinline__ f32x16 mfma(bf16x8 a, bf16x8 b, f32x16 c) { return __builtin_amdgcn_mfma_f32_32x32x16_bf16(a, b, c, 0, 0, 0); }
-__device__ __forceinline__ bf16x8 ld16(const bf16_t* p) { return *(const bf16x8*)p; }
+#define GAS __attribute__((address_space(1)))
+__device__ __forceinline__ bf16x8 ld16(const bf16_t* p) { return *(const GAS bf16x8*)p; }
 __device__ __forceinline__ unsigned cvtpk(float lo, float hi) { typedef float f2 __attribute__((ext_vector_type(2))); typedef __bf16 b2 __attribute__((ext_vector_type(2))); f2 v = {lo, hi}; b2 b = __builtin_convertvector(v, b2); return __builtin_bit_cast(unsigned, b); }
 __device__ __forceinline__ bf16x8 pack8(float a0, float a1, float a2, float a3, float a4, float a5, float a6, float a7) {
     u32x4 w; w.x = cvtpk(a0, a1); w.y = cvtpk(a2, a3); w.z = cvtpk(a4, a5); w.w = cvtpk(a6, a7); return __builtin_bit_cast(bf16x8, w); }
@@ -271,8 +273,10 @@
 #ifndef FAST2
 #define FAST2 1
 #endif
+#define A_P1_TILE(JT, KBP) do { if (2 * (JT) + hfw <= sb) { { const LAS unsigned char* kr = (KBP) + ka_off; const int dbase = qpos - (2 * (JT) + hfw) * 32 - 8 * hi; const LAS float* tp = tbl + (dbase + 32 - 23); f32x16 S[2]; _Pragma("unroll") for (int mp = 0; mp < 2; ++mp) { f32x16 s = {0.f, 0.f, 0.f, 0.f, 0.f, 0.f, 0.f, 0.f, 0.f, 0.f, 0.f, 0.f, 0.f, 0.f, 0.f, 0.f}; _Pragma("unroll") for (int st = 0; st < 4; ++st) s = mfma(*(const LAS bf16x8*)(kr + mp * 128 + st * 32), qf[mp][st], s); S[mp] = s; } float mt0 = NEG, mt1 = NEG; _Pragma("unroll") for (int r = 0; r < 16; ++r) { const int c = (r & 7) + 16 * (r >> 3); const float bb = tp[23 - c]; const bool ok = c <= dbase; const float v0 = ok ? S[0][r] * SC + bb : NEG, v1 = ok ? S[1][r] * SC + bb : NEG; S[0][r] = v0; S[1][r] = v1; mt0 = fmaxf(mt0, v0); mt1 = fmaxf(mt1, v1); } const float mn0 = fmaxf(mx[0], mt0), mn1 = fmaxf(mx[1], mt1); float a0 = 0.f, a1 = 0.f; _Pragma("unroll") for (int r = 0; r < 16; ++r) { a0 += ex2(S[0][r] - mn0); a1 += ex2(S[1][r] - mn1); } sm[0] = sm[0] * ex2(mx[0] - mn0) + a0; mx[0] = mn0; sm[1] = sm[1] * ex2(mx[1] - mn1) + a1; mx[1] = mn1; } } } while (0)
+#define A_P2_TILE(JT, KBP, VBP) do { if (2 * (JT) + hfw <= sb) { { const LAS unsigned char* kr = (KBP) + ka_off; const int dbase = qpos - (2 * (JT) + hfw) * 32 - 8 * hi; const LAS float* tp = tbl + (dbase + 32 - 23); f32x16 s0v = {0.f, 0.f, 0.f, 0.f, 0.f, 0.f, 0.f, 0.f, 0.f, 0.f, 0.f, 0.f, 0.f, 0.f, 0.f, 0.f}, s1v = s0v; _Pragma("unroll") for (int st = 0; st < 4; ++st) { s0v = mfma(*(const LAS bf16x8*)(kr + st * 32), qf[0][st], s0v); s1v = mfma(*(const LAS bf16x8*)(kr + 128 + st * 32), qf[1][st], s1v); } float w[16]; _Pragma("unroll") for (int r = 0; r < 16; ++r) { const int c = (r & 7) + 16 * (r >> 3); const float bb = tp[23 - c]; const float e0 = ex2(s0v[r] * SC + (bb - Mf[0])), e1 = ex2(s1v[r] * SC + (bb - Mf[1])); w[r] = c <= dbase ? (e0 * c0 - e1 * c1) : 0.f; } const bf16x8 pb0 = pack8(w[0], w[1], w[2], w[3], w[4], w[5], w[6], w[7]), pb1 = pack8(w[8], w[9], w[10], w[11], w[12], w[13], w[14], w[15]); const LAS unsigned char* vr = (VBP) + va_off; _Pragma("unroll") for (int k = 0; k < 4; ++k) { O[k] = mfma(*(const LAS bf16x8*)(vr + k * 32 * VROW), pb0, O[k]); O[k] = mfma(*(const LAS bf16x8*)(vr + k * 32 * VROW + 32), pb1, O[k]); } } } } while (0)
 constexpr int KROW = 272, VROW = 144, KBUF = 64 * KROW, VBUF = 128 * VROW;
-__device__ __forceinline__ void attnA_unit(LAS unsigned char* lds, const bf16_t* QK, const bf16_t* VT, bf16_t* ODA, int Mc, int b, int h, int p,
+__device__ __forceinline__ void attnA_unit(LAS unsigned char* lds, const bf16_t* QK, const bf16_t* VT, bf16_t* ODA, int Mc, int b, int h, int blk,
                                            const float* lam4, const float* normg, const float* relb, float lam_init, int tid, int wave, int lane) {
     LAS float* tbl = (LAS float*)lds;
     LAS unsigned char* Kb = lds + 16640; LAS unsigned char* Vb = lds + 16640 + 2 * KBUF;
@@ -282,11 +286,11 @@
     for (int d = tid; d < 4096 + 32; d += 512) tbl[d] = d < 32 ? 0.f : relb[rel_bucket(d - 32) * 16 + h] * LOG2E;
     if (tid < 128) red[tid] = lam4[(tid & 63) + 2 * (tid & 64)] * lam4[64 + (tid & 63) + 2 * (tid & 64)];
     const int hi = lane >> 5, ql = lane & 31;
-    const int sb = (wave < 4) ? (4 * p + wave) : (4 * (31 - p) + 3 - (wave - 4));
+    const int sb = 4 * blk + (wave & 3), hfw = wave >> 2;
     const int qpos = sb * 32 + ql;
     const size_t tokbase = (size_t)b * 4096;
     const float SC = 0.125f * LOG2E;
-    const int NT = 64 - 2 * p;
+    const int NT = 2 * blk + 2;
     const bf16_t* qrow = QK + (tokbase + qpos) * LDQK + h * 128 + hi * 8;
     bf16x8 qf[2][4];
 #pragma unroll
@@ -297,45 +301,33 @@
     const int kl_off = (tid >> 4) * KROW + (tid & 15) * 16;
     const bf16_t* vg = VT + (size_t)(h * 128 + (tid >> 3)) * Mc + tokbase + (tid & 7) * 8;
     const int vl_off = (tid >> 3) * VROW + (tid & 7) * 16;
-    const int ka_off = kperm(ql) * KROW + hi * 16, va_off = ql * VROW + hi * 16;
+    const int ka_off = (hfw * 32 + kperm(ql)) * KROW + hi * 16, va_off = ql * VROW + hi * 16 + hfw * 64;
     bf16x8 kp0, kp1, vp0, vp1;
     kp0 = ld16(kg); kp1 = ld16(kg + (size_t)32 * LDQK);
     *(LAS bf16x8*)(Kb + kl_off) = kp0; *(LAS bf16x8*)(Kb + kl_off + 32 * KROW) = kp1;
     __syncthreads();
     float mx[2] = {NEG, NEG}, sm[2] = {0.f, 0.f};
-    for (int jt = 0; jt < NT; ++jt) {
-        const LAS unsigned char* kb = Kb + (jt & 1) * KBUF;
-        const bool more = jt + 1 < NT;
-        if (more) { const bf16_t* g2 = kg + (size_t)(64 * (jt + 1)) * LDQK; kp0 = ld16(g2); kp1 = ld16(g2 + (size_t)32 * LDQK); }
-        if (2 * jt <= sb) {
-#pragma unroll
-            for (int hf = 0; hf < 2; ++hf) {
-                const LAS unsigned char* kr = kb + ka_off + hf * 32 * KROW;
-                const int dbase = qpos - (2 * jt + hf) * 32 - 8 * hi;
-                const LAS float* tp = tbl + (dbase + 32 - 23);
-                f32x16 S[2];
-#pragma unroll
-                for (int mp = 0; mp < 2; ++mp) { f32x16 s = {0.f, 0.f, 0.f, 0.f, 0.f, 0.f, 0.f, 0.f, 0.f, 0.f, 0.f, 0.f, 0.f, 0.f, 0.f, 0.f};
-#pragma unroll
-                    for (int st = 0; st < 4; ++st) s = mfma(*(const LAS bf16x8*)(kr + mp * 128 + st * 32), qf[mp][st], s);
-                    S[mp] = s; }
-                float mt0 = NEG, mt1 = NEG;
-#pragma unroll
-                for (int r = 0; r < 16; ++r) { const int c = (r & 7) + 16 * (r >> 3); const float bb = tp[23 - c]; const bool ok = c <= dbase;
-                    const float v0 = ok ? S[0][r] * SC + bb : NEG, v1 = ok ? S[1][r] * SC + bb : NEG; S[0][r] = v0; S[1][r] = v1; mt0 = fmaxf(mt0, v0); mt1 = fmaxf(mt1, v1); }
-                const float mn0 = fmaxf(mx[0], mt0), mn1 = fmaxf(mx[1], mt1); float a0 = 0.f, a1 = 0.f;
-#pragma unroll
-                for (int r = 0; r < 16; ++r) { a0 += ex2(S[0][r] - mn0); a1 += ex2(S[1][r] - mn1); }
-                sm[0] = sm[0] * ex2(mx[0] - mn0) + a0; mx[0] = mn0; sm[1] = sm[1] * ex2(mx[1] - mn1) + a1; mx[1] = mn1;
-            }
-        }
-        if (more) { LAS unsigned char* kn = Kb + ((jt + 1) & 1) * KBUF; *(LAS bf16x8*)(kn + kl_off) = kp0; *(LAS bf16x8*)(kn + kl_off + 32 * KROW) = kp1; }
+    bf16x8 kq0, kq1;
+    { const bf16_t* g2 = kg + (size_t)64 * LDQK; kp0 = ld16(g2); kp1 = ld16(g2 + (size_t)32 * LDQK); }
+    for (int jt = 0; jt < NT; jt += 2) {
+        if (jt + 2 < NT) { const bf16_t* g2 = kg + (size_t)(64 * (jt + 2)) * LDQK; kq0 = ld16(g2); kq1 = ld16(g2 + (size_t)32 * LDQK); }
+        A_P1_TILE(jt, Kb);
+        *(LAS bf16x8*)(Kb + KBUF + kl_off) = kp0; *(LAS bf16x8*)(Kb + KBUF + kl_off + 32 * KROW) = kp1;
         __syncthreads();
+        if (jt + 3 < NT) { const bf16_t* g2 = kg + (size_t)(64 * (jt + 3)) * LDQK; kp0 = ld16(g2); kp1 = ld16(g2 + (size_t)32 * LDQK); }
+        A_P1_TILE(jt + 1, Kb + KBUF);
+        if (jt + 2 < NT) { *(LAS bf16x8*)(Kb + kl_off) = kq0; *(LAS bf16x8*)(Kb + kl_off + 32 * KROW) = kq1; }
+        __syncthreads();
     }
     float Mf[2], iL[2];
-#pragma unroll
-    for (int mp = 0; mp < 2; ++mp) { const float mo = xchg32(mx[mp], hi), so = xchg32(sm[mp], hi); const float M = fmaxf(mx[mp], mo);
-        const float L = sm[mp] * ex2(mx[mp] - M) + so * ex2(mo - M); Mf[mp] = M; iL[mp] = 1.0f / L; }
+    { LAS f32x4* ex = (LAS f32x4*)(lds + 90112);
+      ex[wave * 64 + lane] = (f32x4){mx[0], sm[0], mx[1], sm[1]};
+      __syncthreads();
+      const f32x4 pa = ex[wave * 64 + (lane ^ 32)], pb = ex[(wave ^ 4) * 64 + lane], pc = ex[(wave ^ 4) * 64 + (lane ^ 32)];
+#pragma unroll
+      for (int mp = 0; mp < 2; ++mp) { const float M = fmaxf(fmaxf(mx[mp], pa[2 * mp]), fmaxf(pb[2 * mp], pc[2 * mp]));
+          const float L = (sm[mp] * ex2(mx[mp] - M) + pa[2 * mp + 1] * ex2(pa[2 * mp] - M)) + (pb[2 * mp + 1] * ex2(pb[2 * mp] - M) + pc[2 * mp + 1] * ex2(pc[2 * mp] - M));
+          Mf[mp] = M; iL[mp] = 1.0f / L; } }
     float s0 = 0.f, s1 = 0.f;
 #pragma unroll 8
     for (int i = 0; i < 64; ++i) { s0 += red[i]; s1 += red[64 + i]; }
@@ -348,49 +340,49 @@
     *(LAS bf16x8*)(Kb + kl_off) = kp0; *(LAS bf16x8*)(Kb + kl_off + 32 * KROW) = kp1;
     *(LAS bf16x8*)(Vb + vl_off) = vp0; *(LAS bf16x8*)(Vb + vl_off + 64 * VROW) = vp1;
     __syncthreads();
-    for (int jt = 0; jt < NT; ++jt) {
-        const LAS unsigned char* kb = Kb + (jt & 1) * KBUF; const LAS unsigned char* vb = Vb + (jt & 1) * VBUF;
-        const bool more = jt + 1 < NT;
-        if (more) { const bf16_t* g2 = kg + (size_t)(64 * (jt + 1)) * LDQK; kp0 = ld16(g2); kp1 = ld16(g2 + (size_t)32 * LDQK);
-                    const bf16_t* g3 = vg + 64 * (jt + 1); vp0 = ld16(g3); vp1 = ld16(g3 + (size_t)64 * Mc); }
-        if (2 * jt <= sb) {
-#pragma unroll
-            for (int hf = 0; hf < 2; ++hf) {
-                const LAS unsigned char* kr = kb + ka_off + hf * 32 * KROW;
-                const int dbase = qpos - (2 * jt + hf) * 32 - 8 * hi;
-                const LAS float* tp = tbl + (dbase + 32 - 23);
-                f32x16 s0v = {0.f, 0.f, 0.f, 0.f, 0.f, 0.f, 0.f, 0.f, 0.f, 0.f, 0.f, 0.f, 0.f, 0.f, 0.f, 0.f}, s1v = s0v;
-#pragma unroll
-                for (int st = 0; st < 4; ++st) { s0v = mfma(*(const LAS bf16x8*)(kr + st * 32), qf[0][st], s0v); s1v = mfma(*(const LAS bf16x8*)(kr + 128 + st * 32), qf[1][st], s1v); }
-                float w[16];
-#pragma unroll
-                for (int r = 0; r < 16; ++r) { const int c = (r & 7) + 16 * (r >> 3); const float bb = tp[23 - c];
-                    const float e0 = ex2(s0v[r] * SC + (bb - Mf[0])), e1 = ex2(s1v[r] * SC + (bb - Mf[1]));
-                    w[r] = c <= dbase ? (e0 * c0 - e1 * c1) : 0.f; }
-                const bf16x8 pb0 = pack8(w[0], w[1], w[2], w[3], w[4], w[5], w[6], w[7]), pb1 = pack8(w[8], w[9], w[10], w[11], w[12], w[13], w[14], w[15]);
-                const LAS unsigned char* vr = vb + va_off + hf * 64;
-#pragma unroll
-                for (int k = 0; k < 4; ++k) { O[k] = mfma(*(const LAS bf16x8*)(vr + k * 32 * VROW), pb0, O[k]); O[k] = mfma(*(const LAS bf16x8*)(vr + k * 32 * VROW + 32), pb1, O[k]); }
-            }
-        }
-        if (more) { LAS unsigned char* kn = Kb + ((jt + 1) & 1) * KBUF; LAS unsigned char* vn = Vb + ((jt + 1) & 1) * VBUF;
-            *(LAS bf16x8*)(kn + kl_off) = kp0; *(LAS bf16x8*)(kn + kl_off + 32 * KROW) = kp1; *(LAS bf16x8*)(vn + vl_off) = vp0; *(LAS bf16x8*)(vn + vl_off + 64 * VROW) = vp1; }
+    bf16x8 vq0, vq1;
+    { const bf16_t* g2 = kg + (size_t)64 * LDQK; kp0 = ld16(g2); kp1 = ld16(g2 + (size_t)32 * LDQK); const bf16_t* g3 = vg + 64; vp0 = ld16(g3); vp1 = ld16(g3 + (size_t)64 * Mc); }
+    for (int jt = 0; jt < NT; jt += 2) {
+        if (jt + 2 < NT) { const bf16_t* g2 = kg + (size_t)(64 * (jt + 2)) * LDQK; kq0 = ld16(g2); kq1 = ld16(g2 + (size_t)32 * LDQK);
+                           const bf16_t* g3 = vg + 64 * (jt + 2); vq0 = ld16(g3); vq1 = ld16(g3 + (size_t)64 * Mc); }
+        A_P2_TILE(jt, Kb, Vb);
+        *(LAS bf16x8*)(Kb + KBUF + kl_off) = kp0; *(LAS bf16x8*)(Kb + KBUF + kl_off + 32 * KROW) = kp1; *(LAS bf16x8*)(Vb + VBUF + vl_off) = vp0; *(LAS bf16x8*)(Vb + VBUF + vl_off + 64 * VROW) = vp1;
         __syncthreads();
-    }
-    float ss = 0.f;
-#pragma unroll
-    for (int k = 0; k < 4; ++k)
-#pragma unroll
-        for (int r = 0; r < 16; ++r) ss += O[k][r] * O[k][r];
-    ss += xchg32(ss, hi);
-    const float rs = (1.0f / sqrtf(ss * (1.0f / 128.0f) + 1e-5f)) * (1.0f - lam_init);
-    bf16_t* orow = ODA + (tokbase + qpos) * 512 + h * 128 + 4 * hi;
-#pragma unroll
-    for (int k = 0; k < 4; ++k)
-#pragma unroll
-        for (int rr = 0; rr < 4; ++rr) { const int dv = 32 * k + 8 * rr; const f32x4 g = *(const f32x4*)(normg + dv + 4 * hi);
-            u32x2 o; o.x = cvtpk(O[k][4 * rr] * rs * g[0], O[k][4 * rr + 1] * rs * g[1]); o.y = cvtpk(O[k][4 * rr + 2] * rs * g[2], O[k][4 * rr + 3] * rs * g[3]);
-            *(u32x2*)(orow + dv) = o; }
+        if (jt + 3 < NT) { const bf16_t* g2 = kg + (size_t)(64 * (jt + 3)) * LDQK; kp0 = ld16(g2); kp1 = ld16(g2 + (size_t)32 * LDQK);
+                           const bf16_t* g3 = vg + 64 * (jt + 3); vp0 = ld16(g3); vp1 = ld16(g3 + (size_t)64 * Mc); }
+        A_P2_TILE(jt + 1, Kb + KBUF, Vb + VBUF);
+        if (jt + 2 < NT) { *(LAS bf16x8*)(Kb + kl_off) = kq0; *(LAS bf16x8*)(Kb + kl_off + 32 * KROW) = kq1; *(LAS bf16x8*)(Vb + vl_off) = vq0; *(LAS bf16x8*)(Vb + vl_off + 64 * VROW) = vq1; }
+        __syncthreads();
+    }
+    LAS f32x4* oex = (LAS f32x4*)(lds + 16640);
+    if (wave >= 4) {
+#pragma unroll
+        for (int k = 0; k < 4; ++k)
+#pragma unroll
+            for (int rr = 0; rr < 4; ++rr) oex[((wave - 4) * 16 + k * 4 + rr) * 64 + lane] = (f32x4){O[k][4 * rr], O[k][4 * rr + 1], O[k][4 * rr + 2], O[k][4 * rr + 3]};
+    }
+    __syncthreads();
+    if (wave < 4) {
+#pragma unroll
+        for (int k = 0; k < 4; ++k)
+#pragma unroll
+            for (int rr = 0; rr < 4; ++rr) { const f32x4 t = oex[(wave * 16 + k * 4 + rr) * 64 + lane];
+                O[k][4 * rr] += t[0]; O[k][4 * rr + 1] += t[1]; O[k][4 * rr + 2] += t[2]; O[k][4 * rr + 3] += t[3]; }
+        float ss = 0.f;
+#pragma unroll
+        for (int k = 0; k < 4; ++k)
+#pragma unroll
+            for (int r = 0; r < 16; ++r) ss += O[k][r] * O[k][r];
+        ss += xchg32(ss, hi);
+        const float rs = (1.0f / sqrtf(ss * (1.0f / 128.0f) + 1e-5f)) * (1.0f - lam_init);
+        bf16_t* orow = ODA + (tokbase + qpos) * 512 + h * 128 + 4 * hi;
+#pragma unroll
+        for (int k = 0; k < 4; ++k)
+#pragma unroll
+            for (int rr = 0; rr < 4; ++rr) { const int dv = 32 * k + 8 * rr; const f32x4 g = *(const GAS f32x4*)(normg + dv + 4 * hi);
+                u32x2 o; o.x = cvtpk(O[k][4 * rr] * rs * g[0], O[k][4 * rr + 1] * rs * g[1]); o.y = cvtpk(O[k][4 * rr + 2] * rs * g[2], O[k][4 * rr + 3] * rs * g[3]);
+                *(GAS u32x2*)(orow + dv) = o; }
+    }
 }
 
 __device__ __forceinline__ void attnB_unit(const bf16_t* QK, const bf16_t* VT, bf16_t* OSB, int Mc, int b, int h, int qb, int wave, int lane) {
@@ -409,11 +401,21 @@
 #pragma unroll
     for (int k = 0; k < 2; ++k) O[k] = (f32x16){0.f, 0.f, 0.f, 0.f, 0.f, 0.f, 0.f, 0.f, 0.f, 0.f, 0.f, 0.f, 0.f, 0.f, 0.f, 0.f};
     float carry = 0.f;
+    bf16x8 kf[4];
+    { const bf16_t* kr = kbase + (size_t)(sb * 32) * LDQK;
+#pragma unroll
+      for (int st = 0; st < 4; ++st) kf[st] = ld16(kr + st * 16); }
     for (int j = sb; j >= 0; --j) {
-        const bf16_t* kr = kbase + (size_t)(j * 32) * LDQK;
+        bf16x8 vf[4];
+        { const bf16_t* vr = vbase + j * 32;
+#pragma unroll
+          for (int k = 0; k < 2; ++k) { vf[2 * k] = ld16(vr + (size_t)(k * 32) * Mc); vf[2 * k + 1] = ld16(vr + (size_t)(k * 32) * Mc + 16); } }
         f32x16 s = {0.f, 0.f, 0.f, 0.f, 0.f, 0.f, 0.f, 0.f, 0.f, 0.f, 0.f, 0.f, 0.f, 0.f, 0.f, 0.f};
 #pragma unroll
-        for (int st = 0; st < 4; ++st) s = mfma(ld16(kr + st * 16), qf[st], s);
+        for (int st = 0; st < 4; ++st) s = mfma(kf[st], qf[st], s);
+        if (j > 0) { const bf16_t* kr = kbase + (size_t)((j - 1) * 32) * LDQK;
+#pragma unroll
+            for (int st = 0; st < 4; ++st) kf[st] = ld16(kr + st * 16); }
         const int dbase = qpos - j * 32 - 8 * hi;
         float lk[16], zz[16];
 #pragma unroll
@@ -432,9 +434,8 @@
 #pragma unroll
         for (int r = 0; r < 16; ++r) a[r] = ex2(zz[r] + lk[r] + sf[r] + (r < 8 ? add0 : add1));
         const bf16x8 pb0 = pack8(a[0], a[1], a[2], a[3], a[4], a[5], a[6], a[7]), pb1 = pack8(a[8], a[9], a[10], a[11], a[12], a[13], a[14], a[15]);
-        const bf16_t* vr = vbase + j * 32;
-#pragma unroll
-        for (int k = 0; k < 2; ++k) { O[k] = mfma(ld16(vr + (size_t)(k * 32) * Mc), pb0, O[k]); O[k] = mfma(ld16(vr + (size_t)(k * 32) * Mc + 16), pb1, O[k]); }
+#pragma unroll
+        for (int k = 0; k < 2; ++k) { O[k] = mfma(vf[2 * k], pb0, O[k]); O[k] = mfma(vf[2 * k + 1], pb1, O[k]); }
         carry += (T0 + T1) + (P0 + P1);
         if (__all(carry < -160.0f)) break;
     }
@@ -442,7 +443,7 @@
 #pragma unroll
     for (int k = 0; k < 2; ++k)
 #pragma unroll
-        for (int rr = 0; rr < 4; ++rr) { u32x2 o; o.x = cvtpk(O[k][4 * rr], O[k][4 * rr + 1]); o.y = cvtpk(O[k][4 * rr + 2], O[k][4 * rr + 3]); *(u32x2*)(orow + 32 * k + 8 * rr) = o; }
+        for (int rr = 0; rr < 4; ++rr) { u32x2 o; o.x = cvtpk(O[k][4 * rr], O[k][4 * rr + 1]); o.y = cvtpk(O[k][4 * rr + 2], O[k][4 * rr + 3]); *(GAS u32x2*)(orow + 32 * k + 8 * rr) = o; }
 }
 
 __device__ __forceinline__ void attnC_unit(LAS float* tblC, const bf16_t* QK, const bf16_t* VT, float* SCR, float* LSE, bf16_t* ODL, int Mc, int b, int hh, int R,
@@ -474,13 +475,23 @@
             const LAS float* tg = tblC + g * 132;
             float M = NEG, Ll = 0.f;
             const int jt0 = m0 >= 128 ? 0 : ((128 - m0) >> 5);
+            bf16x8 kf[8];
+            { const bf16_t* kr = kbase + ((size_t)(m0 - 128 + 32 * jt0 + kperm(ql)) << ld) * LDQK;
+#pragma unroll
+              for (int st = 0; st < 8; ++st) kf[st] = ld16(kr + st * 16); }
 #pragma unroll 1
             for (int jt = jt0; jt < 5; ++jt) {
                 const int mt0 = m0 - 128 + 32 * jt;
-                const bf16_t* kr = kbase + ((size_t)(mt0 + kperm(ql)) << ld) * LDQK;
+                bf16x8 vf[8];
+                { const bf16_t* vr = vbase + mt0;
+#pragma unroll
+                  for (int k = 0; k < 4; ++k) { vf[2 * k] = ld16(vr + (size_t)(k * 32) * Mc); vf[2 * k + 1] = ld16(vr + (size_t)(k * 32) * Mc + 16); } }
                 f32x16 s = {0.f, 0.f, 0.f, 0.f, 0.f, 0.f, 0.f, 0.f, 0.f, 0.f, 0.f, 0.f, 0.f, 0.f, 0.f, 0.f};
 #pragma unroll
-                for (int st = 0; st < 8; ++st) s = mfma(ld16(kr + st * 16), qf[st], s);
+                for (int st = 0; st < 8; ++st) s = mfma(kf[st], qf[st], s);
+                if (jt + 1 < 5) { const bf16_t* kr = kbase + ((size_t)(mt0 + 32 + kperm(ql)) << ld) * LDQK;
+#pragma unroll
+                    for (int st = 0; st < 8; ++st) kf[st] = ld16(kr + st * 16); }
                 const int jb = 128 - 32 * jt + ql - 8 * hi;
                 float mt = NEG;
 #pragma unroll
@@ -498,9 +509,8 @@
 #pragma unroll
                     for (int r = 0; r < 16; ++r) O[k][r] *= al;
                 const bf16x8 pb0 = pack8(s[0], s[1], s[2], s[3], s[4], s[5], s[6], s[7]), pb1 = pack8(s[8], s[9], s[10], s[11], s[12], s[13], s[14], s[15]);
-                const bf16_t* vr = vbase + mt0;
-#pragma unroll
-                for (int k = 0; k < 4; ++k) { O[k] = mfma(ld16(vr + (size_t)(k * 32) * Mc), pb0, O[k]); O[k] = mfma(ld16(vr + (size_t)(k * 32) * Mc + 16), pb1, O[k]); }
+#pragma unroll
+                for (int k = 0; k < 4; ++k) { O[k] = mfma(vf[2 * k], pb0, O[k]); O[k] = mfma(vf[2 * k + 1], pb1, O[k]); }
             }
             const float L = Ll + xchg32(Ll, hi);
             { const float iL = 1.0f / L;
@@ -512,13 +522,13 @@
             float* srow = SCR + (tokbase + token) * 512 + hh * 128 + 4 * hi;
             float* lp = LSE + (tokbase + token) * 4 + hh;
             if (g > 0) {
-                const float lo = *lp; const float mxl = fmaxf(lo, lse);
+                const float lo = *(const GAS float*)lp; const float mxl = fmaxf(lo, lse);
                 const float ea = ex2(lo - mxl), eb = ex2(lse - mxl); const float inv = 1.0f / (ea + eb);
                 const float wa = ea * inv, wb = eb * inv; lse = mxl + lg2(ea + eb);
 #pragma unroll
                 for (int k = 0; k < 4; ++k)
 #pragma unroll
-                    for (int rr = 0; rr < 4; ++rr) { const f32x4 old = *(const f32x4*)(srow + 32 * k + 8 * rr);
+                    for (int rr = 0; rr < 4; ++rr) { const f32x4 old = *(const GAS f32x4*)(srow + 32 * k + 8 * rr);
 #pragma unroll
                         for (int e = 0; e < 4; ++e) O[k][4 * rr + e] = wa * old[e] + wb * O[k][4 * rr + e]; }
             }
@@ -526,14 +536,14 @@
 #pragma unroll
                 for (int k = 0; k < 4; ++k)
 #pragma unroll
-                    for (int rr = 0; rr < 4; ++rr) *(f32x4*)(srow + 32 * k + 8 * rr) = (f32x4){O[k][4 * rr], O[k][4 * rr + 1], O[k][4 * rr + 2], O[k][4 * rr + 3]};
-                if (hi == 0) *lp = lse;
+                    for (int rr = 0; rr < 4; ++rr) *(GAS f32x4*)(srow + 32 * k + 8 * rr) = (f32x4){O[k][4 * rr], O[k][4 * rr + 1], O[k][4 * rr + 2], O[k][4 * rr + 3]};
+                if (hi == 0) *(GAS float*)lp = lse;
             } else {
                 bf16_t* orow = ODL + (tokbase + token) * 512 + hh * 128 + 4 * hi;
 #pragma unroll
                 for (int k = 0; k < 4; ++k)
 #pragma unroll
-                    for (int rr = 0; rr < 4; ++rr) { u32x2 o; o.x = cvtpk(O[k][4 * rr], O[k][4 * rr + 1]); o.y = cvtpk(O[k][4 * rr + 2], O[k][4 * rr + 3]); *(u32x2*)(orow + 32 * k + 8 * rr) = o; }
+                    for (int rr = 0; rr < 4; ++rr) { u32x2 o; o.x = cvtpk(O[k][4 * rr], O[k][4 * rr + 1]); o.y = cvtpk(O[k][4 * rr + 2], O[k][4 * rr + 3]); *(GAS u32x2*)(orow + 32 * k + 8 * rr) = o; }
             }
         }
         if (g < 2) __syncthreads();
@@ -558,13 +568,13 @@
 __device__ __forceinline__ void transpose_item(const float* W, int K, int N, bf16* WT, LAS float* scr, int item, int lane) {
     const int nblk = N / 32, kb = item / nblk, nb = item - kb * nblk, k0 = 64 * kb, n0 = 32 * nb;
 #pragma unroll 8
-    for (int i = 0; i < 32; ++i) { const int kk = 2 * i + (lane >> 5); scr[kk * 33 + (lane & 31)] = W[(size_t)(k0 + kk) * N + n0 + (lane & 31)]; }
+    for (int i = 0; i < 32; ++i) { const int kk = 2 * i + (lane >> 5); scr[kk * 33 + (lane & 31)] = ((const GAS float*)W)[(size_t)(k0 + kk) * N + n0 + (lane & 31)]; }
     asm volatile("s_waitcnt lgkmcnt(0)" ::: "memory");
     const int c = lane & 7;
 #pragma unroll
     for (int j = 0; j < 4; ++j) { const int n = (lane >> 3) + 8 * j; const LAS float* s = scr + (8 * c) * 33 + n;
         v4u o; o.x = pk2(s[0 * 33], s[1 * 33]); o.y = pk2(s[2 * 33], s[3 * 33]); o.z = pk2(s[4 * 33], s[5 * 33]); o.w = pk2(s[6 * 33], s[7 * 33]);
-        *(v4u*)(WT + (size_t)(n0 + n) * K + k0 + 8 * c) = o; }
+        *(GAS v4u*)(WT + (size_t)(n0 + n) * K + k0 + 8 * c) = o; }
     asm volatile("s_waitcnt lgkmcnt(0)" ::: "memory");
 }
 #define XB_TMO      128
@@ -640,7 +650,7 @@
 __device__ __forceinline__ const float* ldptr(LAS unsigned char* lds, int i) {
     const unsigned long long v = ((LAS unsigned long long*)(lds + PTAB_OFF))[i];
     const unsigned lo = __builtin_amdgcn_readfirstlane((unsigned)v), hi = __builtin_amdgcn_readfirstlane((unsigned)(v >> 32));
-    return (const float*)(((unsigned long long)hi << 32) | lo); }
+    return (const float*)(const GAS float*)(((unsigned long long)hi << 32) | lo); }
 __device__ __forceinline__ void convert_layer(unsigned char* ws, int layer, LAS unsigned char* lds, int gw, int NGW, int wave, int lane) {
     LAS float* scr = (LAS float*)(lds + wave * 16384);
     constexpr int I_IN = 16 * 336, I_BR = 8 * 32, I_O = 16 * 32, I_UP = 16 * 128, I_DN = 64 * 32, I_G = 16 * 32, I_P = 4 * 32;
@@ -657,12 +667,12 @@
     }
     const float* ps = ldptr(lds, 1) + (size_t)layer * MTOK * 256; bf16* pd = (bf16*)(ws + WS_PB);
     for (size_t i = (size_t)gw * 64 + lane; i < (size_t)MTOK * 256 / 8; i += (size_t)NGW * 64) {
-        const f32x4 u = *(const f32x4*)(ps + i * 8), v = *(const f32x4*)(ps + i * 8 + 4);
-        v4u o; o.x = pk2(u[0], u[1]); o.y = pk2(u[2], u[3]); o.z = pk2(v[0], v[1]); o.w = pk2(v[2], v[3]); *(v4u*)(pd + i * 8) = o; }
+        const f32x4 u = *(const GAS f32x4*)(ps + i * 8), v = *(const GAS f32x4*)(ps + i * 8 + 4);
+        v4u o; o.x = pk2(u[0], u[1]); o.y = pk2(u[2], u[3]); o.z = pk2(v[0], v[1]); o.w = pk2(v[2], v[3]); *(GAS v4u*)(pd + i * 8) = o; }
 }
 __device__ __forceinline__ void ln_pass(float* Y, bf16* XB, const float* g, const float* bt, int gw, int NGW, int lane) {
     for (int m = gw; m < MTOK; m += NGW) {
-        f32x4* yr = (f32x4*)(Y + (size_t)m * DM) + lane;
+        GAS f32x4* yr = (GAS f32x4*)(Y + (size_t)m * DM) + lane;
         f32x4 v[4]; float s = 0.f;
 #pragma unroll
         for (int j = 0; j < 4; ++j) { v[j] = yr[64 * j]; s += (v[j][0] + v[j][1]) + (v[j][2] + v[j][3]); }
@@ -670,9 +680,9 @@
 #pragma unroll
         for (int j = 0; j < 4; ++j) { v[j] = v[j] - mean; s2 += (v[j][0] * v[j][0] + v[j][1] * v[j][1]) + (v[j][2] * v[j][2] + v[j][3] * v[j][3]); }
         const float rstd = 1.f / sqrtf(wave_sum(s2, lane) * (1.f / DM) + 1e-5f);
-        unsigned long long* o8 = (unsigned long long*)(XB + (size_t)m * DM) + lane;
-#pragma unroll
-        for (int j = 0; j < 4; ++j) { const f32x4 gv = ((const f32x4*)g)[lane + 64 * j], bv = ((const f32x4*)bt)[lane + 64 * j];
+        GAS unsigned long long* o8 = (GAS unsigned long long*)(XB + (size_t)m * DM) + lane;
+#pragma unroll
+        for (int j = 0; j < 4; ++j) { const f32x4 gv = ((const GAS f32x4*)g)[lane + 64 * j], bv = ((const GAS f32x4*)bt)[lane + 64 * j];
             const f32x4 o = v[j] * rstd * gv + bv; yr[64 * j] = o;
             o8[64 * j] = (unsigned long long)pk2(o[0], o[1]) | ((unsigned long long)pk2(o[2], o[3]) << 32); }
     }
@@ -697,11 +707,11 @@
       convert_layer(ws, 0, lds, gw, NGW, wave, lane);
       const float* xs = ldptr(lds, 0);
       for (size_t i = (size_t)gw * 64 + lane; i < (size_t)MTOK * DM / 8; i += (size_t)NGW * 64) {
-          const f32x4 u = *(const f32x4*)(xs + i * 8), v = *(const f32x4*)(xs + i * 8 + 4);
-          v4u o; o.x = pk2(u[0], u[1]); o.y = pk2(u[2], u[3]); o.z = pk2(v[0], v[1]); o.w = pk2(v[2], v[3]); *(v4u*)(XB + i * 8) = o; } }
+          const f32x4 u = *(const GAS f32x4*)(xs + i * 8), v = *(const GAS f32x4*)(xs + i * 8 + 4);
+          v4u o; o.x = pk2(u[0], u[1]); o.y = pk2(u[2], u[3]); o.z = pk2(v[0], v[1]); o.w = pk2(v[2], v[3]); *(GAS v4u*)(XB + i * 8) = o; } }
     grid.sync();
     const XcdBarrier xbar = xcd_barrier_post(barw, bst);
-#ifdef PROBE_ATT2
+#if defined(PROBE_ATT2) || defined(PROBE_GEMM2)
     int rep = 0;
 #endif
     for (int step = 0; step < NLAYER * 18; ++step) {
@@ -710,8 +720,10 @@
         const int lane = tid & 63, wave = __builtin_amdgcn_readfirstlane(tid >> 6);
         int bid = bid0; asm volatile("" : "+s"(bid));
         const int gw = bid * 8 + wave;
-        unsigned char* ws = a.ws; asm volatile("" : "+s"(ws));
-        float* outp = a.out; asm volatile("" : "+s"(outp));
+        unsigned char* ws_ = a.ws; asm volatile("" : "+s"(ws_));
+        float* outp_ = a.out; asm volatile("" : "+s"(outp_));
+        unsigned char* ws = (unsigned char*)(GAS unsigned char*)ws_;
+        float* outp = (float*)(GAS float*)outp_;
         bf16* XB = (bf16*)(ws + WS_XB);
         int kind = 3; bool sync = true;
         pg8::Gemm g{nullptr, nullptr, 0, 0, 0};
@@ -751,8 +763,9 @@
 #ifdef PROBE_A2
             for (int rep = 0; rep < 2; ++rep)
 #endif
-            for (int u = bid; u < 256; u += G)
-                att::attnA_unit(lds, QK, VT, (bf16*)(ws + WS_ODA), MC, u >> 6, (u >> 4) & 3, u & 15, ldptr(lds, 3) + layer * 256, ldptr(lds, 4) + layer * 128, ldptr(lds, 17), lam_init, tid, wave, lane);
+            for (int u = bid; u < 512; u += G) {
+                const int v = u & 255, p = v & 15, blk = (u < 256) ? p : 31 - p;
+                att::attnA_unit(lds, QK, VT, (bf16*)(ws + WS_ODA), MC, v >> 6, (v >> 4) & 3, blk, ldptr(lds, 3) + layer * 256, ldptr(lds, 4) + layer * 128, ldptr(lds, 17), lam_init, tid, wave, lane); }
 #endif
 #ifndef NO_C
             for (int u = bid; u < 128; u += G)
@@ -769,6 +782,9 @@
                if (layer + 1 < NLAYER) convert_layer(ws, layer + 1, lds, gw, NGW, wave, lane); }
 #ifdef PROBE_ATT2
         if (kind == 2) { if (rep == 0) { rep = 1; --step; sync = false; } else rep = 0; }
+#endif
+#ifdef PROBE_GEMM2
+        if (kind == 0) { if (rep == 0) { rep = 1; --step; sync = false; } else rep = 0; }
 #endif
         if (sync && step + 1 < NLAYER * 18) { xcd_barrier(xbar);
 #ifdef PROBE_SYNC2
```
